# Optimization experiments

Measured on AMD Instinct MI355X. Metric: run time of the kernel, lower is better.

Reference implementation:

```python
"""One inference step (DEPTH layers) of a chunk-causal hybrid streaming encoder.

Each layer: pre-RMSNorm -> ONE combined input projection whose columns are split among
two parallel head groups reading the same normalised input:
  A) multi-scale causal pooling mixer (4 channel groups, trailing windows 2/4/8/16, mean minus
     token, per-group linear map, per-channel scale) times a SiLU gate,
  B) multi-head latent attention (low-rank q and kv, decoupled shared rotary key, per-head
     QK RMS-norm, block-causal chunk mask) times a SiLU gate;
branch outputs concatenated -> ONE output projection -> residual; then a Gemma-3n style
per-layer input embedding p[i] projected to D_MODEL, gated by sigmoid(gate(rmsnorm(residual))).

Inputs:
  x_prompt (BATCH, SEQ, D_MODEL), x_sample (DEC_BATCH, DEC_SEQ, D_MODEL)
  cache_ckv   (DEPTH, DEC_BATCH, PAST_LEN, KV_RANK)   normalised kv latent of past frames
  cache_krope (DEPTH, DEC_BATCH, PAST_LEN, D_ROPE)    normalised, rotated shared rope key
  state_pool  (DEPTH, DEC_BATCH, POOL_HIST, D_POOL)   last 15 pooling-branch input rows
  p_prompt (DEPTH, BATCH, SEQ, D_PLE), p_sample (DEPTH, DEC_BATCH, DEC_SEQ, D_PLE)
  followed by the per-layer weights (leading DEPTH axis).
Returns the tuple
  (y_prompt (BATCH, SEQ, D_MODEL), y_sample (DEC_BATCH, DEC_SEQ, D_MODEL),
   new_ckv_prompt (DEPTH, BATCH, SEQ, KV_RANK), new_krope_prompt (DEPTH, BATCH, SEQ, D_ROPE),
   new_pool_prompt (DEPTH, BATCH, POOL_HIST, D_POOL),
   new_ckv_sample (DEPTH, DEC_BATCH, DEC_SEQ, KV_RANK), new_krope_sample (DEPTH, DEC_BATCH, DEC_SEQ, D_ROPE),
   new_pool_sample (DEPTH, DEC_BATCH, POOL_HIST, D_POOL)).
"""
import jax, jax.numpy as jnp
from jax import lax

D_MODEL = 2048
BATCH = 4
SEQ = 2048
DEPTH = 1
DEC_BATCH = 32
DEC_SEQ = 16
PAST_LEN = 2048

CHUNK = 64
Q_BLOCK = 128
D_MIX = D_MODEL
D_POOL = D_MIX // 2
POOL_WINDOWS = (2, 4, 8, 16)
N_POOL_GROUPS = len(POOL_WINDOWS)
POOL_GROUP = D_POOL // N_POOL_GROUPS
POOL_HIST = max(POOL_WINDOWS) - 1
N_HEADS = 8
D_NOPE = 128
D_ROPE = 64
D_V = 128
D_MLA = N_HEADS * D_V
Q_RANK = D_MODEL // 4
KV_RANK = D_MODEL // 8
D_PLE = 256
ROPE_THETA = 10000.0
EPS = 1e-6
ATTN_SCALE = (D_NOPE + D_ROPE) ** -0.5
NEG_INF = -1e30
D_IN = 2 * D_POOL + Q_RANK + KV_RANK + D_ROPE + D_MLA
SPLIT_IDX = (D_POOL, 2 * D_POOL, 2 * D_POOL + Q_RANK, 2 * D_POOL + Q_RANK + KV_RANK,
             2 * D_POOL + Q_RANK + KV_RANK + D_ROPE)


def rms_norm(x, g):
    xf = x.astype(jnp.float32)
    y = xf * lax.rsqrt(jnp.mean(xf * xf, axis=-1, keepdims=True) + EPS)
    return (y * g.astype(jnp.float32)).astype(x.dtype)


def rope_angles(pos):
    inv = ROPE_THETA ** (-(jnp.arange(0, D_ROPE, 2, dtype=jnp.float32) / D_ROPE))
    ang = pos.astype(jnp.float32)[:, None] * inv[None, :]
    return jnp.cos(ang), jnp.sin(ang)


def apply_rope(x, cos, sin):
    xf = x.astype(jnp.float32)
    x1, x2 = xf[..., :D_ROPE // 2], xf[..., D_ROPE // 2:]
    return jnp.concatenate([x1 * cos - x2 * sin, x2 * cos + x1 * sin], axis=-1).astype(x.dtype)


def multiscale_pool(u_hist, u, pos0, w_pool, pool_scale):
    B, T, C = u.shape
    ucat = jnp.concatenate([u_hist, u], axis=1).astype(jnp.float32)
    cs = jnp.concatenate([jnp.zeros((B, 1, C), jnp.float32), jnp.cumsum(ucat, axis=1)], axis=1)
    end = cs[:, POOL_HIST + 1:]
    pos = pos0 + jnp.arange(T)
    means = []
    for gi, w in enumerate(POOL_WINDOWS):
        sl = slice(gi * POOL_GROUP, (gi + 1) * POOL_GROUP)
        start = cs[:, POOL_HIST + 1 - w:POOL_HIST + 1 - w + T, sl]
        cnt = jnp.minimum(pos + 1, w).astype(jnp.float32)[None, :, None]
        means.append((end[..., sl] - start) / cnt)
    d = (jnp.concatenate(means, axis=-1) - u.astype(jnp.float32)).astype(u.dtype)
    d = d.reshape(B, T, N_POOL_GROUPS, POOL_GROUP)
    out = jnp.einsum('btgc,gcd->btgd', d, w_pool).reshape(B, T, C)
    return out * pool_scale


def chunk_causal_attention(q_nope, q_rope, k_nope, k_rope, v, q_pos, k_pos):
    B, T, H, _ = q_nope.shape
    blk = Q_BLOCK if T % Q_BLOCK == 0 else T
    nb = T // blk
    k_chunk = k_pos // CHUNK

    def to_blocks(a):
        return jnp.moveaxis(a.reshape((B, nb, blk) + a.shape[2:]), 1, 0)

    def one_block(args):
        qn, qr, qp = args
        s = (jnp.einsum('bqhd,bkhd->bhqk', qn, k_nope).astype(jnp.float32)
             + jnp.einsum('bqhr,bkr->bhqk', qr, k_rope).astype(jnp.float32)) * ATTN_SCALE
        mask = k_chunk[None, :] <= (qp // CHUNK)[:, None]
        s = jnp.where(mask[None, None], s, NEG_INF)
        pr = jax.nn.softmax(s, axis=-1).astype(v.dtype)
        return jnp.einsum('bhqk,bkhd->bqhd', pr, v)

    out = lax.map(one_block, (to_blocks(q_nope), to_blocks(q_rope), q_pos.reshape(nb, blk)))
    return jnp.moveaxis(out, 0, 1).reshape(B, T, H, D_V)


def hybrid_layer(x, p, pool_hist, ckv_hist, krope_hist, norm_g, w_in, q_norm_g, w_uq, kv_norm_g,
                 w_ukv, q_nope_g, q_rope_g, k_nope_g, k_rope_g, w_pool, pool_scale, w_out,
                 ple_norm_g, w_ple_gate, b_ple_gate, w_ple):
    B, T, _ = x.shape
    pos0 = ckv_hist.shape[1]
    xn = rms_norm(x, norm_g)
    u, g_pool, c_q, c_kv, k_r, g_mla = jnp.split(xn @ w_in, SPLIT_IDX, axis=-1)
    pool_out = multiscale_pool(pool_hist, u, pos0, w_pool, pool_scale) * jax.nn.silu(g_pool)
    new_pool = jnp.concatenate([pool_hist, u], axis=1)[:, -POOL_HIST:]
    q_pos = pos0 + jnp.arange(T)
    cos, sin = rope_angles(q_pos)
    q = (rms_norm(c_q, q_norm_g) @ w_uq).reshape(B, T, N_HEADS, D_NOPE + D_ROPE)
    q_nope = rms_norm(q[..., :D_NOPE], q_nope_g)
    q_rope = apply_rope(rms_norm(q[..., D_NOPE:], q_rope_g), cos[:, None], sin[:, None])
    ckv_new = rms_norm(c_kv, kv_norm_g)
    krope_new = apply_rope(rms_norm(k_r, k_rope_g), cos, sin)
    ckv_all = jnp.concatenate([ckv_hist, ckv_new], axis=1)
    krope_all = jnp.concatenate([krope_hist, krope_new], axis=1)
    S = ckv_all.shape[1]
    kv = (ckv_all @ w_ukv).reshape(B, S, N_HEADS, D_NOPE + D_V)
    k_nope = rms_norm(kv[..., :D_NOPE], k_nope_g)
    v = kv[..., D_NOPE:]
    attn = chunk_causal_attention(q_nope, q_rope, k_nope, krope_all, v, q_pos, jnp.arange(S))
    mla_out = attn.reshape(B, T, D_MLA) * jax.nn.silu(g_mla)
    h = x + jnp.concatenate([pool_out, mla_out], axis=-1) @ w_out
    gate = jax.nn.sigmoid(rms_norm(h, ple_norm_g) @ w_ple_gate + b_ple_gate)
    y = h + gate * (p @ w_ple)
    return y, ckv_new, krope_new, new_pool


def setup_inputs(seed: int = 0) -> dict:
    key = jax.random.key(seed)
    ks = jax.random.split(key, 32)
    f32 = jnp.float32

    def nrm(k, shape, scale=1.0):
        return jax.random.normal(k, shape, f32) * scale

    def gain(k, n):
        return 1.0 + 0.1 * jax.random.normal(k, (DEPTH, n), f32)

    return {
        'x_prompt': nrm(ks[0], (BATCH, SEQ, D_MODEL)),
        'x_sample': nrm(ks[1], (DEC_BATCH, DEC_SEQ, D_MODEL)),
        'cache_ckv': nrm(ks[2], (DEPTH, DEC_BATCH, PAST_LEN, KV_RANK)),
        'cache_krope': nrm(ks[3], (DEPTH, DEC_BATCH, PAST_LEN, D_ROPE)),
        'state_pool': nrm(ks[4], (DEPTH, DEC_BATCH, POOL_HIST, D_POOL)),
        'p_prompt': nrm(ks[5], (DEPTH, BATCH, SEQ, D_PLE)),
        'p_sample': nrm(ks[6], (DEPTH, DEC_BATCH, DEC_SEQ, D_PLE)),
        'norm_g': gain(ks[7], D_MODEL),
        'w_in': nrm(ks[8], (DEPTH, D_MODEL, D_IN), D_MODEL ** -0.5),
        'q_norm_g': gain(ks[9], Q_RANK),
        'w_uq': nrm(ks[10], (DEPTH, Q_RANK, N_HEADS * (D_NOPE + D_ROPE)), Q_RANK ** -0.5),
        'kv_norm_g': gain(ks[11], KV_RANK),
        'w_ukv': nrm(ks[12], (DEPTH, KV_RANK, N_HEADS * (D_NOPE + D_V)), KV_RANK ** -0.5),
        'q_nope_g': gain(ks[13], D_NOPE),
        'q_rope_g': gain(ks[14], D_ROPE),
        'k_nope_g': gain(ks[15], D_NOPE),
        'k_rope_g': gain(ks[16], D_ROPE),
        'w_pool': nrm(ks[17], (DEPTH, N_POOL_GROUPS, POOL_GROUP, POOL_GROUP), POOL_GROUP ** -0.5),
        'pool_scale': gain(ks[18], D_POOL),
        'w_out': nrm(ks[19], (DEPTH, D_MIX, D_MODEL), D_MIX ** -0.5),
        'ple_norm_g': gain(ks[20], D_MODEL),
        'w_ple_gate': nrm(ks[21], (DEPTH, D_MODEL, D_MODEL), D_MODEL ** -0.5),
        'b_ple_gate': nrm(ks[22], (DEPTH, D_MODEL), 0.01),
        'w_ple': nrm(ks[23], (DEPTH, D_PLE, D_MODEL), D_PLE ** -0.5),
    }


def reference(x_prompt, x_sample, cache_ckv, cache_krope, state_pool, p_prompt, p_sample,
              norm_g, w_in, q_norm_g, w_uq, kv_norm_g, w_ukv, q_nope_g, q_rope_g, k_nope_g,
              k_rope_g, w_pool, pool_scale, w_out, ple_norm_g, w_ple_gate, b_ple_gate, w_ple):
    yp, ys = x_prompt, x_sample
    B, dt = x_prompt.shape[0], x_prompt.dtype
    ckv_p, kr_p, pool_p, ckv_s, kr_s, pool_s = [], [], [], [], [], []
    for i in range(DEPTH):
        w = (norm_g[i], w_in[i], q_norm_g[i], w_uq[i], kv_norm_g[i], w_ukv[i], q_nope_g[i],
             q_rope_g[i], k_nope_g[i], k_rope_g[i], w_pool[i], pool_scale[i], w_out[i],
             ple_norm_g[i], w_ple_gate[i], b_ple_gate[i], w_ple[i])
        yp, c1, k1, s1 = hybrid_layer(
            yp, p_prompt[i], jnp.zeros((B, POOL_HIST, D_POOL), dt),
            jnp.zeros((B, 0, KV_RANK), dt), jnp.zeros((B, 0, D_ROPE), dt), *w)
        ys, c2, k2, s2 = hybrid_layer(ys, p_sample[i], state_pool[i], cache_ckv[i], cache_krope[i], *w)
        ckv_p.append(c1); kr_p.append(k1); pool_p.append(s1)
        ckv_s.append(c2); kr_s.append(k2); pool_s.append(s2)
    return (yp, ys, jnp.stack(ckv_p), jnp.stack(kr_p), jnp.stack(pool_p),
            jnp.stack(ckv_s), jnp.stack(kr_s), jnp.stack(pool_s))
```

## Files before the change

kernel.hip:

```cpp
#include <hip/hip_runtime.h>
#include <hip/hip_bf16.h>
#include <cstdio>
#include <cstdint>

#ifndef DUP_PHASE
#define DUP_PHASE -1
#endif
#ifndef MK_N_LAUNCHES
#define MK_N_LAUNCHES 1
#endif

#define LAS __attribute__((address_space(3)))
#define GAS __attribute__((address_space(1)))
typedef unsigned short bf16_t;
typedef short bf16x8 __attribute__((ext_vector_type(8)));
typedef short s16x4 __attribute__((ext_vector_type(4)));
typedef float f32x4 __attribute__((ext_vector_type(4)));
typedef float f32x16 __attribute__((ext_vector_type(16)));
typedef unsigned u32x4 __attribute__((ext_vector_type(4)));
typedef unsigned u32x2 __attribute__((ext_vector_type(2)));
typedef float f32x2_t __attribute__((ext_vector_type(2)));
typedef __bf16 bf16x2_t __attribute__((ext_vector_type(2)));

constexpr int DM = 2048, NBATCH = 4, SEQ = 2048, DBATCH = 32, DSEQ = 16, PAST = 2048;
constexpr int MP = NBATCH * SEQ, MS = DBATCH * DSEQ, MT = MP + MS;
constexpr int DPOOL = 1024, NHEAD = 8, DNOPE = 128, DROPE = 64, DV = 128, QRANK = 512, KVRANK = 256, DPLE = 256;
constexpr int DQK = DNOPE + DROPE;
constexpr int DIN = 3904, DINP = 4096;
constexpr int SKV_S = PAST + DSEQ;
constexpr int POOLH = 15;
constexpr int MZ = 9216;
constexpr float EPS = 1e-6f;
constexpr float C2 = 0.07216878364870322f * 1.4426950408889634f;
constexpr size_t O_Y = 0, O_CKVP = 17825792, O_KRP = 19922944, O_POOLP = 20447232, O_CKVS = 20508672, O_KRS = 20639744, O_POOLS = 20672512;

constexpr size_t MiB = 1u << 20;
constexpr size_t WS_CTL = 0, CTL_ZERO_BYTES = 128 * 1024;
constexpr size_t WS_WIN = 1 * MiB;
constexpr size_t WS_WUQ = 17 * MiB;
constexpr size_t WS_WUKV = 18 * MiB + MiB / 2;
constexpr size_t WS_WPOOL = 19 * MiB + MiB / 2;
constexpr size_t WS_WOUT = 20 * MiB;
constexpr size_t WS_WGATE = 28 * MiB;
constexpr size_t WS_WPLE = 36 * MiB;
constexpr size_t WS_COS = 37 * MiB;
constexpr size_t WS_SIN = 37 * MiB + MiB / 2;
constexpr size_t WS_SSQCQ = 38 * MiB;
constexpr size_t WS_SSQH = 38 * MiB + MiB / 2;
constexpr size_t WS_CKVN = 39 * MiB;
constexpr size_t WS_KRN = 43 * MiB + MiB / 2;
constexpr size_t WS_PBF = 45 * MiB;
constexpr size_t WS_XN = 49 * MiB + MiB / 2;
constexpr size_t WS_KRB = 227 * MiB;
constexpr int CKVT_LD = 2080; constexpr size_t CKVT_B = (size_t)KVRANK * CKVT_LD * 2; constexpr int NBT_A = 20;
constexpr size_t OB_CKVB = 0, OB_CKVT = (size_t)DBATCH * CKVT_B;
static_assert(2 * (size_t)DBATCH * CKVT_B <= (size_t)MT * DM * 4, "cache copies fit in the y region of d_out");
constexpr int NB_EARLY = 0;
constexpr size_t WS_UBF = 83 * MiB + MiB / 2;
constexpr size_t WS_CQ = 101 * MiB + MiB / 2;
constexpr size_t WS_MIX = WS_UBF;
constexpr size_t WS_SGP = 117 * MiB + MiB / 2;
constexpr size_t WS_Z = 134 * MiB + MiB / 2;
constexpr size_t WS_PV = WS_SGP;
constexpr size_t WS_SGM = 152 * MiB + MiB / 2;
constexpr size_t WS_QCAT = 169 * MiB + MiB / 2;
constexpr size_t WS_KCAT = 195 * MiB;
constexpr size_t WS_HBF = WS_QCAT;
constexpr size_t WS_V = 211 * MiB;
constexpr size_t WS_END = 256 * MiB;
static_assert(WS_MIX + (size_t)MT * DM * 2 <= WS_SGP && WS_PV + (size_t)MT * DM * 2 <= WS_SGM && WS_HBF + (size_t)MT * DM * 2 <= WS_V && WS_END <= 256 * MiB, "d_ws map");
static_assert(WS_KRB + (size_t)DBATCH * PAST * DROPE * 2 <= WS_END && WS_V + 16 * MiB <= WS_KRB, "d_ws map (cache copies)");

constexpr int RING_BYTES = 131072;
constexpr int SCR_OFF = RING_BYTES;
constexpr int SCR_BYTES = 16384;
constexpr int MISC_OFF = SCR_OFF + SCR_BYTES;
constexpr int LDS_BYTES = 151552;

#define LDS_WAIT() asm volatile("s_waitcnt lgkmcnt(0)" ::: "memory")
#define VM_WAIT() asm volatile("s_waitcnt vmcnt(0)" ::: "memory")
#define WG_BAR() do { asm volatile("s_waitcnt lgkmcnt(0)" ::: "memory"); __builtin_amdgcn_s_barrier(); asm volatile("" ::: "memory"); } while (0)
#define SBAR() __builtin_amdgcn_sched_barrier(0)
__device__ __forceinline__ unsigned cvtpk(float lo, float hi) { f32x2_t v = {lo, hi}; bf16x2_t b = __builtin_convertvector(v, bf16x2_t); return __builtin_bit_cast(unsigned, b); }
__device__ __forceinline__ u32x4 pack8(f32x4 a, f32x4 b) { u32x4 w; w.x = cvtpk(a[0], a[1]); w.y = cvtpk(a[2], a[3]); w.z = cvtpk(b[0], b[1]); w.w = cvtpk(b[2], b[3]); return w; }
typedef __amdgpu_buffer_rsrc_t rsrc_t;
__device__ __forceinline__ rsrc_t make_rsrc(const void* p, unsigned bytes) { return __builtin_amdgcn_make_buffer_rsrc(const_cast<void*>(p), 0, bytes, 0x00020000); }
__device__ __forceinline__ void st16_wt(rsrc_t r, unsigned byteoff, u32x4 v) { __builtin_amdgcn_raw_buffer_store_b128(v, r, byteoff, 0, 16); }
__device__ __forceinline__ void st16_wt(rsrc_t r, unsigned byteoff, f32x4 v) { __builtin_amdgcn_raw_buffer_store_b128(__builtin_bit_cast(u32x4, v), r, byteoff, 0, 16); }
__device__ __forceinline__ float bf2f(unsigned short h) { return __uint_as_float((unsigned)h << 16); }
__device__ __forceinline__ float silu_f(float v) { return v / (1.f + __expf(-v)); }
__device__ __forceinline__ float sigmoid_f(float v) { return 1.f / (1.f + __expf(-v)); }
__device__ __forceinline__ float wave_sum(float v) {
#pragma unroll
    for (int o = 1; o < 64; o <<= 1) v += __shfl_xor(v, o);
    return v;
}
__device__ __forceinline__ int lane_id() { int l; asm volatile("v_mbcnt_lo_u32_b32 %0, -1, 0\n\tv_mbcnt_hi_u32_b32 %0, -1, %0" : "=v"(l)); return l; }
#define TIDX(wv) (((wv) << 6) | lane_id())
__device__ __forceinline__ int row_pos(int row) { return row < MP ? (row & (SEQ - 1)) : PAST + ((row - MP) & (DSEQ - 1)); }

#define AS4 __attribute__((address_space(4)))
__device__ __forceinline__ const float* arg_in(int k) {
    const char AS4* p = (const char AS4*)__builtin_amdgcn_kernarg_segment_ptr(); int off = k * 8; asm volatile("" : "+s"(off));
    return *(const float* const AS4*)(p + off);
}
#define AIN(k) arg_in(k)

namespace pg8 {
constexpr int BM = 256, BK = 64, HALF = 128, HTB = HALF * BK * 2, STAGE_BYTES = 8 * HTB, NXCD = 8, WGM = 8;
__host__ __device__ __forceinline__ int lds_byte(int r, int c) { const int st = (r >> 4) * 2 + (c >> 5), rr = r & 15, cc = c & 31, ob = rr * 64 + cc * 2; return st * 1024 + (ob ^ (((ob >> 9) & 1) << 5)); }
__host__ __device__ __forceinline__ void stage_rc(int b, int& R, int& C) { const int st = b / 1024, sb = b % 1024, swz = sb ^ (((sb >> 9) & 1) << 5); R = (st >> 1) * 16 + swz / 64; C = (st & 1) * 32 + (swz % 64) / 2; }
__host__ __device__ __forceinline__ int perm32(int rho) { const int n = rho >> 4, i = rho & 15; return 8 * (i >> 2) + 4 * n + (i & 3); }

struct Unit { const char* A; const char* B; int lda, ldb, nt, type, row0, pn, half, slice, uid; };
__device__ __forceinline__ void grid_map(int L, int nM, int nN, int& pm, int& pn) {
    const int nwg = nM * nN; int wgid = L; { const int q = nwg / NXCD, r = nwg % NXCD, xcd = wgid % NXCD, off = wgid / NXCD; wgid = (xcd < r ? xcd * (q + 1) : r * (q + 1) + (xcd - r) * q) + off; }
    const int nig = WGM * nN, gid = wgid / nig, fm = gid * WGM, gsz = (nM - fm) < WGM ? (nM - fm) : WGM;
    pm = fm + ((wgid % nig) % gsz); pn = (wgid % nig) / gsz;
}

template <class Sched, class Epi>
__device__ __forceinline__ void gemm_phase(LAS unsigned char* lds, LAS unsigned char* scr, const Sched& S, const Epi& E, int wv) {
    const int wid = wv, lane = lane_id(), tid = (wv << 6) | lane, wr = wid >> 2, wc = wid & 3, fr = lane & 15, fq = lane >> 4;
    Unit cur, nxt; int ui = 0;
    if (!S.get(0, cur)) return;
    int RA[2], RB[2], CC[2];
#pragma unroll
    for (int i = 0; i < 2; ++i) { int R, C; stage_rc(tid * 16 + i * 8192, R, C); RA[i] = R * 2; RB[i] = ((R & ~31) + perm32(R & 31)) * 2; CC[i] = C * 2; }
    unsigned voffA[2], voffB[2], nvA[2], nvB[2];
#pragma unroll
    for (int i = 0; i < 2; ++i) { voffA[i] = (unsigned)(RA[i] * cur.lda + CC[i]); voffB[i] = (unsigned)(RB[i] * cur.ldb + CC[i]); }
    const size_t kstep = (size_t)(BK * 2);
    unsigned hA = cur.half ? 0u : (unsigned)(HALF * cur.lda * 2), hB = (unsigned)(HALF * cur.ldb * 2);
    const unsigned ldsw = (unsigned)wid * 1024u;
    const int aoff = lds_byte(wr * 64 + fr, fq * 8), boff = lds_byte(wc * 32 + fr, fq * 8);
#define PG8_SA(b, h) (((b) * 2 + (h)) * HTB)
#define PG8_SB(b, h) ((4 + (b) * 2 + (h)) * HTB)
#define PG8_STAGE(bufoff, gbase, voff) do { _Pragma("unroll") for (int _i = 0; _i < 2; ++_i) \
        __builtin_amdgcn_global_load_lds((const unsigned*)((const char*)(gbase) + (voff)[_i]), (LAS unsigned*)(lds + (bufoff) + ldsw + _i * 8192), 16, 0, 0); } while (0)
#define PG8_LDA(dst, b, h) do { _Pragma("unroll") for (int m = 0; m < 4; ++m) _Pragma("unroll") for (int k = 0; k < 2; ++k) dst[m][k] = *(const LAS bf16x8*)(lds + PG8_SA(b, h) + aoff + m * 2048 + k * 1024); } while (0)
#define PG8_LDB(dst, b, h) do { _Pragma("unroll") for (int n = 0; n < 2; ++n) _Pragma("unroll") for (int k = 0; k < 2; ++k) dst[n][k] = *(const LAS bf16x8*)(lds + PG8_SB(b, h) + boff + n * 2048 + k * 1024); } while (0)
#define PG8_MMA(ai, bj, At, Bt) do { __builtin_amdgcn_s_setprio(1); _Pragma("unroll") for (int m = 0; m < 4; ++m) _Pragma("unroll") for (int n = 0; n < 2; ++n) _Pragma("unroll") for (int k = 0; k < 2; ++k) \
        acc[ai][bj][m][n] = __builtin_amdgcn_mfma_f32_16x16x32_bf16(Bt[n][k], At[m][k], acc[ai][bj][m][n], 0, 0, 0); __builtin_amdgcn_s_setprio(0); } while (0)
#define PG8_WAIT_V(n) asm volatile("s_waitcnt vmcnt(" #n ")" ::: "memory")
#define PG8_WAIT_L(n) asm volatile("s_waitcnt lgkmcnt(" #n ")" ::: "memory")
#define PG8_BAR __builtin_amdgcn_s_barrier()
#define PG8_SCHED __builtin_amdgcn_sched_barrier(0)
    f32x4 acc[2][2][4][2];
    { int fr_e = fr, fq_e = fq; asm volatile("" : "+v"(fr_e), "+v"(fq_e)); E.init(acc, cur, wr, wc, fr_e, fq_e); }
    bf16x8 At[4][2], B0[2][2], B1[2][2];
    const char* cA = cur.A; const char* cB = cur.B;
    int rot = ((S.c & 7) * cur.nt) >> 3, nrot = 0;
    S.a_ready(cur, wid);
    { const size_t k0 = (size_t)rot * kstep, k1 = (size_t)((rot + 1) & (cur.nt - 1)) * kstep;
    PG8_STAGE(PG8_SB(0, 0), cB + k0, voffB); PG8_STAGE(PG8_SB(0, 1), cB + hB + k0, voffB); PG8_STAGE(PG8_SA(0, 0), cA + k0, voffA); PG8_STAGE(PG8_SA(0, 1), cA + hA + k0, voffA);
    if (wr == 1) PG8_BAR;
    PG8_WAIT_V(2); PG8_BAR;
    PG8_STAGE(PG8_SB(1, 0), cB + k1, voffB); PG8_STAGE(PG8_SA(1, 0), cA + k1, voffA); PG8_STAGE(PG8_SB(1, 1), cB + hB + k1, voffB); }
    PG8_WAIT_V(6); PG8_BAR;
    for (;;) {
        const bool has_next = S.get(ui + 1, nxt);
        if (!has_next) nxt = cur;
#pragma unroll
        for (int i = 0; i < 2; ++i) { nvA[i] = (unsigned)(RA[i] * nxt.lda + CC[i]); nvB[i] = (unsigned)(RB[i] * nxt.ldb + CC[i]); }
        const unsigned nhA = nxt.half ? 0u : (unsigned)(HALF * nxt.lda * 2), nhB = (unsigned)(HALF * nxt.ldb * 2);
        const char* nA = nxt.A; const char* nB = nxt.B; nrot = ((S.c & 7) * nxt.nt) >> 3; const int nmask = nxt.nt - 1;
        int nt = __builtin_amdgcn_readfirstlane(cur.nt); asm volatile("" : "+s"(nt));
        const bool full = !cur.half;
        for (int t = 0; t < nt; t += 2) {
            const bool last = (t == nt - 2);
            if (last && has_next) S.a_ready(nxt, wid);
            const size_t o1 = (size_t)((t + 1 + rot) & (nt - 1)) * kstep;
            const size_t o2 = (size_t)(last ? (nrot & nmask) : ((t + 2 + rot) & (nt - 1))) * kstep, o3 = (size_t)(last ? ((nrot + 1) & nmask) : ((t + 3 + rot) & (nt - 1))) * kstep;
            const char* a1 = cA + o1;
            const char* a2 = (last ? nA : cA) + o2; const char* b2 = (last ? nB : cB) + o2;
            const char* a3 = (last ? nA : cA) + o3; const char* b3 = (last ? nB : cB) + o3;
            const unsigned hA2 = last ? nhA : hA, hB2 = last ? nhB : hB;
            unsigned vA2[2], vB2[2];
#pragma unroll
            for (int i = 0; i < 2; ++i) { vA2[i] = last ? nvA[i] : voffA[i]; vB2[i] = last ? nvB[i] : voffB[i]; }
            PG8_LDB(B0, 0, 0); PG8_LDB(B1, 0, 1); PG8_SCHED; PG8_LDA(At, 0, 0); PG8_STAGE(PG8_SA(1, 1), a1 + hA, voffA);
            PG8_WAIT_V(8); PG8_WAIT_L(0); PG8_BAR; PG8_MMA(0, 0, At, B0); PG8_MMA(0, 1, At, B1); PG8_BAR; PG8_SCHED;
            if (full) PG8_LDA(At, 0, 1);
            PG8_STAGE(PG8_SB(0, 0), b2, vB2); PG8_STAGE(PG8_SB(0, 1), b2 + hB2, vB2); PG8_STAGE(PG8_SA(0, 0), a2, vA2);
            PG8_WAIT_V(8); PG8_WAIT_L(0); PG8_BAR; if (full) { PG8_MMA(1, 0, At, B0); PG8_MMA(1, 1, At, B1); } PG8_BAR; PG8_SCHED;
            PG8_LDB(B0, 1, 0); PG8_LDB(B1, 1, 1); PG8_SCHED; PG8_LDA(At, 1, 0); PG8_STAGE(PG8_SA(0, 1), a2 + hA2, vA2);
            PG8_WAIT_V(8); PG8_WAIT_L(0); PG8_BAR; PG8_MMA(0, 0, At, B0); PG8_MMA(0, 1, At, B1); PG8_BAR; PG8_SCHED;
            if (full) PG8_LDA(At, 1, 1);
            PG8_STAGE(PG8_SB(1, 0), b3, vB2); PG8_STAGE(PG8_SB(1, 1), b3 + hB2, vB2); PG8_STAGE(PG8_SA(1, 0), a3, vA2);
            PG8_WAIT_V(8); PG8_WAIT_L(0); PG8_BAR; if (full) { PG8_MMA(1, 0, At, B0); PG8_MMA(1, 1, At, B1); } PG8_BAR; PG8_SCHED;
        }
        if (wr == 0) PG8_BAR;
        bool run_epi = true;
        if constexpr (Sched::SPLITK) {
            if (cur.slice >= 0) {
                constexpr int NSLICE = 4; constexpr unsigned SLABB = HALF * BM * 4;
                float* sl = S.slab(cur); const rsrc_t rs = make_rsrc(sl, NSLICE * SLABB); const unsigned lo = (unsigned)(wid * 16 * 64 + lane) * 16u;
#pragma unroll
                for (int bj = 0; bj < 2; ++bj)
#pragma unroll
                    for (int m = 0; m < 4; ++m)
#pragma unroll
                        for (int n = 0; n < 2; ++n) st16_wt(rs, (unsigned)cur.slice * SLABB + lo + (unsigned)(bj * 8 + m * 2 + n) * 1024u, acc[0][bj][m][n]);
                asm volatile("s_waitcnt vmcnt(0)" ::: "memory");
                PG8_BAR; asm volatile("" ::: "memory");
                volatile LAS unsigned* TK = (volatile LAS unsigned*)(lds + MISC_OFF) + 27;
                if (wid == 0 && lane == 0) { const unsigned old = __hip_atomic_fetch_add(S.ticket(cur), 1u, __ATOMIC_RELAXED, __HIP_MEMORY_SCOPE_AGENT);
                    if (old == NSLICE - 1) { __builtin_amdgcn_fence(__ATOMIC_ACQUIRE, "agent"); asm volatile("s_waitcnt vmcnt(0)" ::: "memory"); }
                    *TK = old; }
                asm volatile("s_waitcnt lgkmcnt(0)" ::: "memory"); PG8_BAR; asm volatile("" ::: "memory");
                run_epi = (*TK == NSLICE - 1);
                if (run_epi) {
#pragma unroll
                    for (int sp = 0; sp < NSLICE; ++sp) if (sp != cur.slice) { const char* ob = (const char*)sl + (size_t)sp * SLABB + lo;
#pragma unroll
                        for (int bj = 0; bj < 2; ++bj)
#pragma unroll
                            for (int m = 0; m < 4; ++m)
#pragma unroll
                                for (int n = 0; n < 2; ++n) acc[0][bj][m][n] += *(const f32x4*)(ob + (bj * 8 + m * 2 + n) * 1024); }
                }
                asm volatile("s_waitcnt lgkmcnt(0)" ::: "memory"); PG8_BAR; asm volatile("" ::: "memory");
            }
        }
        if (run_epi) {
        { int fr_e = fr, fq_e = fq; asm volatile("" : "+v"(fr_e), "+v"(fq_e));
          E(acc, cur, wr, wc, fr_e, fq_e, scr); }
        S.done(cur, wid);
        }
        if (!has_next) break;
        { int fr_e = fr, fq_e = fq; asm volatile("" : "+v"(fr_e), "+v"(fq_e)); E.init(acc, nxt, wr, wc, fr_e, fq_e); }
        cur = nxt; cA = nA; cB = nB; hA = nhA; hB = nhB; rot = nrot; ++ui;
#pragma unroll
        for (int i = 0; i < 2; ++i) { voffA[i] = nvA[i]; voffB[i] = nvB[i]; }
        if (wr == 1) PG8_BAR;
    }
    PG8_WAIT_V(0);
    PG8_BAR;
#undef PG8_SA
#undef PG8_SB
#undef PG8_STAGE
#undef PG8_LDA
#undef PG8_LDB
#undef PG8_MMA
#undef PG8_WAIT_V
#undef PG8_WAIT_L
#undef PG8_BAR
#undef PG8_SCHED
}

typedef f32x4 Acc[2][2][4][2];
__device__ __forceinline__ void acc_zero(Acc& acc) {
#pragma unroll
    for (int a = 0; a < 2; ++a)
#pragma unroll
        for (int b = 0; b < 2; ++b)
#pragma unroll
            for (int m = 0; m < 4; ++m)
#pragma unroll
                for (int n = 0; n < 2; ++n) acc[a][b][m][n] = (f32x4){0.f, 0.f, 0.f, 0.f};
}
#define EPI_INIT_ZERO __device__ __forceinline__ void init(Acc& acc, const Unit&, int, int, int, int) const { acc_zero(acc); }
template <int NG>
__device__ __forceinline__ void xwave_rowsum(float (&p)[NG][2][4], LAS unsigned char* scr, int wr, int wc, int fr, int fq) {
    LAS float* red = (LAS float*)scr;
    if (fq == 0) {
#pragma unroll
        for (int gq = 0; gq < NG; ++gq)
#pragma unroll
            for (int ai = 0; ai < 2; ++ai)
#pragma unroll
                for (int m = 0; m < 4; ++m) red[gq * 1024 + (ai * HALF + wr * 64 + m * 16 + fr) * 4 + wc] = p[gq][ai][m];
    }
    WG_BAR();
#pragma unroll
    for (int gq = 0; gq < NG; ++gq)
#pragma unroll
        for (int ai = 0; ai < 2; ++ai)
#pragma unroll
            for (int m = 0; m < 4; ++m) { const f32x4 v = *(const LAS f32x4*)(red + gq * 1024 + (ai * HALF + wr * 64 + m * 16 + fr) * 4); p[gq][ai][m] = (v[0] + v[1]) + (v[2] + v[3]); }
    WG_BAR();
}
__device__ __forceinline__ float sq4(f32x4 v) { return (v[0] * v[0] + v[1] * v[1]) + (v[2] * v[2] + v[3] * v[3]); }
__device__ __forceinline__ float fq_sum(float s) { s += __shfl_xor(s, 16); s += __shfl_xor(s, 32); return s; }

struct EpiBf16 {
    EPI_INIT_ZERO
    bf16_t* O; int ldc; int wt;
    __device__ __forceinline__ void operator()(Acc& acc, const Unit& u, int wr, int wc, int fr, int fq, LAS unsigned char*) const {
        const int row0 = u.row0 + wr * 64 + fr, col0 = u.pn * BM + wc * 32 + 8 * fq;
        if (wt) { const rsrc_t rO = make_rsrc(O, (unsigned)MT * DM * 2);
#pragma unroll
            for (int ai = 0; ai < 2; ++ai) if (ai == 0 || !u.half)
#pragma unroll
                for (int m = 0; m < 4; ++m) { const unsigned off = (unsigned)((row0 + ai * HALF + m * 16) * ldc + col0) * 2u;
#pragma unroll
                    for (int bj = 0; bj < 2; ++bj) st16_wt(rO, off + bj * HALF * 2, pack8(acc[ai][bj][m][0], acc[ai][bj][m][1])); }
            return; }
#pragma unroll
        for (int ai = 0; ai < 2; ++ai) if (ai == 0 || !u.half)
#pragma unroll
            for (int m = 0; m < 4; ++m) { bf16_t* rp = O + (size_t)(row0 + ai * HALF + m * 16) * ldc + col0;
#pragma unroll
                for (int bj = 0; bj < 2; ++bj) *(u32x4*)(rp + bj * HALF) = pack8(acc[ai][bj][m][0], acc[ai][bj][m][1]); }
    }
};

struct EpiInProj {
    EPI_INIT_ZERO
    unsigned char* ws; float* out;
    __device__ __forceinline__ void operator()(Acc& acc, const Unit& u, int wr, int wc, int fr, int fq, LAS unsigned char* scr) const {
        const float* kvg = arg_in(11); const float* krg = arg_in(16);
        bf16_t* UBF = (bf16_t*)(ws + WS_UBF); bf16_t* SGP = (bf16_t*)(ws + WS_SGP); bf16_t* CQ = (bf16_t*)(ws + WS_CQ); bf16_t* CKVN = (bf16_t*)(ws + WS_CKVN); bf16_t* SGM = (bf16_t*)(ws + WS_SGM); bf16_t* KRN = (bf16_t*)(ws + WS_KRN);
        float* SSQCQ = (float*)(ws + WS_SSQCQ); const float* COS = (const float*)(ws + WS_COS); const float* SIN = (const float*)(ws + WS_SIN);
        const int row0 = u.row0 + wr * 64 + fr, cl = wc * 32 + 8 * fq, pn = u.pn;
        if (pn < 4) {
            const bool tail = (((u.row0 >> 8) & 7) == 7) || (u.row0 >= MP);
#pragma unroll
            for (int ai = 0; ai < 2; ++ai) if (ai == 0 || !u.half)
#pragma unroll
                for (int m = 0; m < 4; ++m) { const int row = row0 + ai * HALF + m * 16; bf16_t* rp = UBF + (size_t)row * DPOOL + pn * BM + cl;
#pragma unroll
                    for (int bj = 0; bj < 2; ++bj) *(u32x4*)(rp + bj * HALF) = pack8(acc[ai][bj][m][0], acc[ai][bj][m][1]);
                    if (tail) { float* dst = nullptr;
                        if (row < MP) { const int t = row & (SEQ - 1), b = row >> 11; if (t >= SEQ - POOLH) dst = out + O_POOLP + (size_t)(b * POOLH + t - (SEQ - POOLH)) * DPOOL; }
                        else { const int s = row - MP, b = s >> 4, t = s & 15; if (t >= 1) dst = out + O_POOLS + (size_t)(b * POOLH + t - 1) * DPOOL; }
                        if (dst) { dst += pn * BM + cl;
#pragma unroll
                            for (int bj = 0; bj < 2; ++bj) { *(f32x4*)(dst + bj * HALF) = acc[ai][bj][m][0]; *(f32x4*)(dst + bj * HALF + 4) = acc[ai][bj][m][1]; } } } }
        } else if (pn < 8 || (pn >= 11 && pn < 15)) {
            bf16_t* G0 = pn < 8 ? SGP + (pn - 4) * BM : SGM + (pn - 11) * BM;
#pragma unroll
            for (int ai = 0; ai < 2; ++ai) if (ai == 0 || !u.half)
#pragma unroll
                for (int m = 0; m < 4; ++m) { bf16_t* rp = G0 + (size_t)(row0 + ai * HALF + m * 16) * 1024 + cl;
#pragma unroll
                    for (int bj = 0; bj < 2; ++bj) { f32x4 a = acc[ai][bj][m][0], b = acc[ai][bj][m][1];
#pragma unroll
                        for (int j = 0; j < 4; ++j) { a[j] = silu_f(a[j]); b[j] = silu_f(b[j]); }
                        *(u32x4*)(rp + bj * HALF) = pack8(a, b); } }
        } else if (pn < 10) {
#pragma unroll
            for (int ai = 0; ai < 2; ++ai) if (ai == 0 || !u.half)
#pragma unroll
                for (int m = 0; m < 4; ++m) { const int row = row0 + ai * HALF + m * 16; bf16_t* rp = CQ + (size_t)row * QRANK + (pn - 8) * BM + cl; float s = 0.f;
#pragma unroll
                    for (int bj = 0; bj < 2; ++bj) { *(u32x4*)(rp + bj * HALF) = pack8(acc[ai][bj][m][0], acc[ai][bj][m][1]); s += sq4(acc[ai][bj][m][0]) + sq4(acc[ai][bj][m][1]); }
                    s = fq_sum(s);
                    if (fq == 0) SSQCQ[(size_t)row * 8 + (pn - 8) * 4 + wc] = s; }
        } else if (pn == 10) {
            float p[1][2][4];
#pragma unroll
            for (int ai = 0; ai < 2; ++ai) if (ai == 0 || !u.half)
#pragma unroll
                for (int m = 0; m < 4; ++m) { float s = 0.f;
#pragma unroll
                    for (int bj = 0; bj < 2; ++bj) s += sq4(acc[ai][bj][m][0]) + sq4(acc[ai][bj][m][1]);
                    p[0][ai][m] = fq_sum(s); }
            xwave_rowsum<1>(p, scr, wr, wc, fr, fq);
            f32x4 gv[2][2];
#pragma unroll
            for (int bj = 0; bj < 2; ++bj) { gv[bj][0] = *(const f32x4*)(kvg + bj * HALF + cl); gv[bj][1] = *(const f32x4*)(kvg + bj * HALF + cl + 4); }
#pragma unroll
            for (int ai = 0; ai < 2; ++ai) if (ai == 0 || !u.half)
#pragma unroll
                for (int m = 0; m < 4; ++m) { const int row = row0 + ai * HALF + m * 16; const float r = 1.0f / sqrtf(p[0][ai][m] * (1.f / KVRANK) + EPS);
                    float* dst = (row < MP ? out + O_CKVP + (size_t)row * KVRANK : out + O_CKVS + (size_t)(row - MP) * KVRANK) + cl; bf16_t* rp = CKVN + (size_t)row * KVRANK + cl;
#pragma unroll
                    for (int bj = 0; bj < 2; ++bj) { const f32x4 a = acc[ai][bj][m][0] * r * gv[bj][0], b = acc[ai][bj][m][1] * r * gv[bj][1];
                        *(f32x4*)(dst + bj * HALF) = a; *(f32x4*)(dst + bj * HALF + 4) = b; *(u32x4*)(rp + bj * HALF) = pack8(a, b); } }
        } else {
            if (wc == 0) {
                f32x4 g1[2], g2[2];
#pragma unroll
                for (int n = 0; n < 2; ++n) { g1[n] = *(const f32x4*)(krg + 8 * fq + 4 * n); g2[n] = *(const f32x4*)(krg + 32 + 8 * fq + 4 * n); }
#pragma unroll
                for (int ai = 0; ai < 2; ++ai) if (ai == 0 || !u.half)
#pragma unroll
                    for (int m = 0; m < 4; ++m) { const int row = row0 + ai * HALF + m * 16; float s = 0.f;
#pragma unroll
                        for (int n = 0; n < 2; ++n) s += sq4(acc[ai][0][m][n]) + sq4(acc[ai][1][m][n]);
                        s = fq_sum(s); const float r = 1.0f / sqrtf(s * (1.f / DROPE) + EPS); const int pos = row_pos(row);
                        float* dst = (row < MP ? out + O_KRP + (size_t)row * DROPE : out + O_KRS + (size_t)(row - MP) * DROPE) + 8 * fq; bf16_t* rp = KRN + (size_t)row * DROPE + 8 * fq;
                        f32x4 o1[2], o2[2];
#pragma unroll
                        for (int n = 0; n < 2; ++n) { const f32x4 cs = *(const f32x4*)(COS + pos * 32 + 8 * fq + 4 * n), sn = *(const f32x4*)(SIN + pos * 32 + 8 * fq + 4 * n);
                            const f32x4 y1 = acc[ai][0][m][n] * r * g1[n], y2 = acc[ai][1][m][n] * r * g2[n]; o1[n] = y1 * cs - y2 * sn; o2[n] = y2 * cs + y1 * sn; }
                        *(f32x4*)(dst) = o1[0]; *(f32x4*)(dst + 4) = o1[1]; *(f32x4*)(dst + 32) = o2[0]; *(f32x4*)(dst + 36) = o2[1];
                        *(u32x4*)(rp) = pack8(o1[0], o1[1]); *(u32x4*)(rp + 32) = pack8(o2[0], o2[1]); }
            }
        }
    }
};

struct EpiQ {
    EPI_INIT_ZERO
    unsigned char* ws; const float* gqn; const float* gkn; const float* gqr;
    __device__ __forceinline__ void operator()(Acc& acc, const Unit& u, int wr, int wc, int fr, int fq, LAS unsigned char* scr) const {
        bf16_t* QCAT = (bf16_t*)(ws + WS_QCAT); const float* SSQCQ = (const float*)(ws + WS_SSQCQ); const float* COS = (const float*)(ws + WS_COS); const float* SIN = (const float*)(ws + WS_SIN);
        const int row0 = u.row0 + wr * 64 + fr, pn = u.pn;
        { f32x4 sa[2][4], sb[2][4];
#pragma unroll
          for (int ai = 0; ai < 2; ++ai) if (ai == 0 || !u.half)
#pragma unroll
              for (int m = 0; m < 4; ++m) { const float* sp = SSQCQ + (size_t)(row0 + ai * HALF + m * 16) * 8; sa[ai][m] = *(const f32x4*)sp; sb[ai][m] = *(const f32x4*)(sp + 4); }
#pragma unroll
          for (int ai = 0; ai < 2; ++ai) if (ai == 0 || !u.half)
#pragma unroll
              for (int m = 0; m < 4; ++m) { const f32x4 a = sa[ai][m], b = sb[ai][m];
                const float rq = 1.0f / sqrtf((((a[0] + a[1]) + (a[2] + a[3])) + ((b[0] + b[1]) + (b[2] + b[3]))) * (1.f / QRANK) + EPS);
#pragma unroll
                for (int bj = 0; bj < 2; ++bj)
#pragma unroll
                    for (int n = 0; n < 2; ++n) acc[ai][bj][m][n] *= rq; }
          asm volatile("" ::: "memory"); }
        if (pn < 4) {
            float p[2][2][4];
#pragma unroll
            for (int bj = 0; bj < 2; ++bj)
#pragma unroll
                for (int ai = 0; ai < 2; ++ai) if (ai == 0 || !u.half)
#pragma unroll
                    for (int m = 0; m < 4; ++m) p[bj][ai][m] = fq_sum(sq4(acc[ai][bj][m][0]) + sq4(acc[ai][bj][m][1]));
            xwave_rowsum<2>(p, scr, wr, wc, fr, fq);
            const int d0 = wc * 32 + 8 * fq; f32x4 gg[2];
#pragma unroll
            for (int n = 0; n < 2; ++n) gg[n] = *(const f32x4*)(gqn + d0 + 4 * n) * *(const f32x4*)(gkn + d0 + 4 * n) * C2;
#pragma unroll
            for (int ai = 0; ai < 2; ++ai) if (ai == 0 || !u.half)
#pragma unroll
                for (int m = 0; m < 4; ++m) { const int row = row0 + ai * HALF + m * 16;
#pragma unroll
                    for (int bj = 0; bj < 2; ++bj) { const float rn = 1.0f / sqrtf(p[bj][ai][m] * (1.f / DNOPE) + EPS);
                        *(u32x4*)(QCAT + (size_t)row * (NHEAD * DQK) + (2 * pn + bj) * DQK + d0) = pack8(acc[ai][bj][m][0] * rn * gg[0], acc[ai][bj][m][1] * rn * gg[1]); } }
        } else {
            const int hd = 4 * (pn - 4) + wc; f32x4 g1[2], g2[2];
#pragma unroll
            for (int n = 0; n < 2; ++n) { g1[n] = *(const f32x4*)(gqr + 8 * fq + 4 * n) * C2; g2[n] = *(const f32x4*)(gqr + 32 + 8 * fq + 4 * n) * C2; }
#pragma unroll
            for (int ai = 0; ai < 2; ++ai) if (ai == 0 || !u.half)
#pragma unroll
                for (int m = 0; m < 4; ++m) { const int row = row0 + ai * HALF + m * 16; float s = 0.f;
#pragma unroll
                    for (int n = 0; n < 2; ++n) s += sq4(acc[ai][0][m][n]) + sq4(acc[ai][1][m][n]);
                    s = fq_sum(s); const float r = 1.0f / sqrtf(s * (1.f / DROPE) + EPS); const int pos = row_pos(row);
                    f32x4 o1[2], o2[2];
#pragma unroll
                    for (int n = 0; n < 2; ++n) { const f32x4 cs = *(const f32x4*)(COS + pos * 32 + 8 * fq + 4 * n), sn = *(const f32x4*)(SIN + pos * 32 + 8 * fq + 4 * n);
                        const f32x4 y1 = acc[ai][0][m][n] * r * g1[n], y2 = acc[ai][1][m][n] * r * g2[n]; o1[n] = y1 * cs - y2 * sn; o2[n] = y2 * cs + y1 * sn; }
                    bf16_t* rp = QCAT + (size_t)row * (NHEAD * DQK) + hd * DQK + DNOPE + 8 * fq;
                    *(u32x4*)(rp) = pack8(o1[0], o1[1]); *(u32x4*)(rp + 32) = pack8(o2[0], o2[1]); }
        }
    }
};

struct EpiKV {
    EPI_INIT_ZERO
    unsigned char* ws;
    __device__ __forceinline__ void operator()(Acc& acc, const Unit& u, int wr, int wc, int fr, int fq, LAS unsigned char* scr) const {
        bf16_t* KCAT = (bf16_t*)(ws + WS_KCAT); bf16_t* V = (bf16_t*)(ws + WS_V);
        const int row0 = u.row0 + wr * 64 + fr, d0 = wc * 32 + 8 * fq, hd = u.pn;
        float p[1][2][4];
#pragma unroll
        for (int ai = 0; ai < 2; ++ai) if (ai == 0 || !u.half)
#pragma unroll
            for (int m = 0; m < 4; ++m) p[0][ai][m] = fq_sum(sq4(acc[ai][0][m][0]) + sq4(acc[ai][0][m][1]));
        xwave_rowsum<1>(p, scr, wr, wc, fr, fq);
#pragma unroll
        for (int ai = 0; ai < 2; ++ai) if (ai == 0 || !u.half)
#pragma unroll
            for (int m = 0; m < 4; ++m) { const int row = row0 + ai * HALF + m * 16; const float rk = 1.0f / sqrtf(p[0][ai][m] * (1.f / DNOPE) + EPS);
                *(u32x4*)(KCAT + (size_t)row * (NHEAD * DNOPE) + hd * DNOPE + d0) = pack8(acc[ai][0][m][0] * rk, acc[ai][0][m][1] * rk);
                *(u32x4*)(V + (size_t)row * (NHEAD * DV) + hd * DV + d0) = pack8(acc[ai][1][m][0], acc[ai][1][m][1]); }
    }
};

struct EpiOut {
    const float* xp; const float* xs; float* Y; unsigned char* ws;
    __device__ __forceinline__ void init(Acc& acc, const Unit& u, int wr, int wc, int fr, int fq) const {
        const int row0 = u.row0 + wr * 64 + fr, col0 = u.pn * BM + wc * 32 + 8 * fq;
#pragma unroll
        for (int ai = 0; ai < 2; ++ai)
#pragma unroll
            for (int m = 0; m < 4; ++m) { const int row = row0 + ai * HALF + m * 16; const float* xr = (row < MP ? xp + (size_t)row * DM : xs + (size_t)(row - MP) * DM) + col0;
#pragma unroll
                for (int bj = 0; bj < 2; ++bj) { if (ai == 0 || !u.half) { acc[ai][bj][m][0] = *(const f32x4*)(xr + bj * HALF); acc[ai][bj][m][1] = *(const f32x4*)(xr + bj * HALF + 4); }
                                                 else { acc[ai][bj][m][0] = (f32x4){0.f, 0.f, 0.f, 0.f}; acc[ai][bj][m][1] = (f32x4){0.f, 0.f, 0.f, 0.f}; } } }
    }
    __device__ __forceinline__ void operator()(Acc& acc, const Unit& u, int wr, int wc, int fr, int fq, LAS unsigned char* scr) const {
        float* SSQH = (float*)(ws + WS_SSQH); const rsrc_t rH = make_rsrc(ws + WS_HBF, (unsigned)MT * DM * 2);
        const int row0 = u.row0 + wr * 64 + fr, col0 = u.pn * BM + wc * 32 + 8 * fq;
        float p[1][2][4];
#pragma unroll
        for (int ai = 0; ai < 2; ++ai) if (ai == 0 || !u.half)
#pragma unroll
            for (int m = 0; m < 4; ++m) { const int row = row0 + ai * HALF + m * 16; float s = 0.f;
#pragma unroll
                for (int bj = 0; bj < 2; ++bj) { const f32x4 a = acc[ai][bj][m][0], b = acc[ai][bj][m][1];
                    const unsigned eo = (unsigned)(row * DM + col0 + bj * HALF);
                    st16_wt(rH, eo * 2u, pack8(a, b)); s += sq4(a) + sq4(b); }
                p[0][ai][m] = fq_sum(s); }
        xwave_rowsum<1>(p, scr, wr, wc, fr, fq);
        if (wc == 0 && fq == 0) {
#pragma unroll
            for (int ai = 0; ai < 2; ++ai) if (ai == 0 || !u.half)
#pragma unroll
                for (int m = 0; m < 4; ++m) __hip_atomic_store(SSQH + (size_t)(row0 + ai * HALF + m * 16) * 8 + u.pn, p[0][ai][m], __ATOMIC_RELAXED, __HIP_MEMORY_SCOPE_AGENT);
        }
    }
};

struct EpiGate {
    EPI_INIT_ZERO
    float* Y; unsigned char* ws; const float* bias;
    __device__ __forceinline__ void operator()(Acc& acc, const Unit& u, int wr, int wc, int fr, int fq, LAS unsigned char*) const {
        const bf16_t* PV = (const bf16_t*)(ws + WS_PV); const bf16_t* HB = (const bf16_t*)(ws + WS_HBF); const float* SSQH = (const float*)(ws + WS_SSQH);
        const int row0 = u.row0 + wr * 64 + fr, col0 = u.pn * BM + wc * 32 + 8 * fq;
        f32x4 bv[2][2];
#pragma unroll
        for (int bj = 0; bj < 2; ++bj) { bv[bj][0] = *(const f32x4*)(bias + col0 + bj * HALF); bv[bj][1] = *(const f32x4*)(bias + col0 + bj * HALF + 4); }
#pragma unroll
        for (int ai = 0; ai < 2; ++ai) if (ai == 0 || !u.half)
#pragma unroll
            for (int m = 0; m < 4; ++m) { const int row = row0 + ai * HALF + m * 16; const f32x4 sa = *(const f32x4*)(SSQH + (size_t)row * 8), sb = *(const f32x4*)(SSQH + (size_t)row * 8 + 4);
                const float rh = 1.0f / sqrtf((((sa[0] + sa[1]) + (sa[2] + sa[3])) + ((sb[0] + sb[1]) + (sb[2] + sb[3]))) * (1.f / DM) + EPS);
#pragma unroll
                for (int bj = 0; bj < 2; ++bj) { float* yp = Y + (size_t)row * DM + col0 + bj * HALF; const u32x4 pw = *(const u32x4*)(PV + (size_t)row * DM + col0 + bj * HALF);
                    const u32x4 hw = *(const u32x4*)(HB + (size_t)row * DM + col0 + bj * HALF);
                    f32x4 h0 = {__uint_as_float(hw.x << 16), __uint_as_float(hw.x & 0xffff0000u), __uint_as_float(hw.y << 16), __uint_as_float(hw.y & 0xffff0000u)};
                    f32x4 h1 = {__uint_as_float(hw.z << 16), __uint_as_float(hw.z & 0xffff0000u), __uint_as_float(hw.w << 16), __uint_as_float(hw.w & 0xffff0000u)}; const f32x4 g0 = acc[ai][bj][m][0] * rh + bv[bj][0], g1 = acc[ai][bj][m][1] * rh + bv[bj][1];
                    h0[0] += sigmoid_f(g0[0]) * __uint_as_float(pw.x << 16); h0[1] += sigmoid_f(g0[1]) * __uint_as_float(pw.x & 0xffff0000u);
                    h0[2] += sigmoid_f(g0[2]) * __uint_as_float(pw.y << 16); h0[3] += sigmoid_f(g0[3]) * __uint_as_float(pw.y & 0xffff0000u);
                    h1[0] += sigmoid_f(g1[0]) * __uint_as_float(pw.z << 16); h1[1] += sigmoid_f(g1[1]) * __uint_as_float(pw.z & 0xffff0000u);
                    h1[2] += sigmoid_f(g1[2]) * __uint_as_float(pw.w << 16); h1[3] += sigmoid_f(g1[3]) * __uint_as_float(pw.w & 0xffff0000u);
                    *(f32x4*)yp = h0; *(f32x4*)(yp + 4) = h1; }
                if (m & 1) asm volatile("" ::: "memory"); }
    }
};

struct SchedP1 { const char* ws; int c, G;
    static constexpr bool SPLITK = false;
    __device__ __forceinline__ float* slab(const Unit&) const { return nullptr; }
    __device__ __forceinline__ unsigned* ticket(const Unit&) const { return nullptr; }
    __device__ __forceinline__ void a_ready(const Unit&, int) const {}
    __device__ __forceinline__ void done(const Unit&, int) const {}
    __device__ __forceinline__ bool get(int i, Unit& u) const {
        constexpr int NF = 32 * 16, NH = 4 * 16; int nf = (NF - c + G - 1) / G; nf = nf < 0 ? 0 : nf;
        u.lda = DM; u.ldb = DM; u.nt = DM / BK; u.type = 0; u.slice = -1; u.uid = 0;
        if (i < nf) { int pm, pn; grid_map(c + i * G, 32, 16, pm, pn); u.row0 = pm * BM; u.pn = pn; u.half = 0; }
        else { const int t = c + (i - nf) * G; if (t >= NH) return false; u.row0 = MP + (t >> 4) * HALF; u.pn = t & 15; u.half = 1; }
        u.A = ws + WS_XN + (size_t)u.row0 * DM * 2; u.B = ws + WS_WIN + (size_t)u.pn * BM * DM * 2; return true; }
};
struct SchedP2 { const char* ws; int c, G;
    static constexpr bool SPLITK = false;
    __device__ __forceinline__ float* slab(const Unit&) const { return nullptr; }
    __device__ __forceinline__ unsigned* ticket(const Unit&) const { return nullptr; }
    __device__ __forceinline__ void a_ready(const Unit&, int) const {}
    __device__ __forceinline__ void done(const Unit&, int) const {}
    __device__ __forceinline__ bool get(int i, Unit& u) const {
        int L = c + i * G, pm, pn; u.half = 0; u.slice = -1; u.uid = 0;
        if (L < 204) { grid_map(L, 34, 6, pm, pn); u.type = 0; u.lda = QRANK; u.ldb = QRANK; u.nt = QRANK / BK; u.row0 = pm * BM; u.pn = pn;
            u.A = ws + WS_CQ + (size_t)u.row0 * QRANK * 2; u.B = ws + WS_WUQ + (size_t)pn * BM * QRANK * 2; return true; }
        L -= 204;
        if (L < 256) { grid_map(L, 32, 8, pm, pn); u.type = 1; u.lda = KVRANK; u.ldb = KVRANK; u.nt = KVRANK / BK; u.row0 = pm * BM; u.pn = pn;
            u.A = ws + WS_CKVN + (size_t)u.row0 * KVRANK * 2; u.B = ws + WS_WUKV + (size_t)pn * BM * KVRANK * 2; return true; }
        L -= 256;
        if (L < 144) { grid_map(L, 36, 4, pm, pn); u.type = 2; u.lda = DPOOL; u.ldb = 256; u.nt = 4; u.row0 = pm * BM; u.pn = pn;
            u.A = ws + WS_UBF + ((size_t)u.row0 * DPOOL + pn * 256) * 2; u.B = ws + WS_WPOOL + (size_t)pn * BM * 256 * 2; return true; }
        return false; }
};
struct EpiP2 { unsigned char* ws;
    EPI_INIT_ZERO
    __device__ __forceinline__ void operator()(Acc& acc, const Unit& u, int wr, int wc, int fr, int fq, LAS unsigned char* scr) const {
        if (u.type == 0) { const EpiQ q{ws, arg_in(13), arg_in(15), arg_in(14)}; q(acc, u, wr, wc, fr, fq, scr); }
        else if (u.type == 1) { const EpiKV kv{ws}; kv(acc, u, wr, wc, fr, fq, scr); }
        else { const EpiBf16 z{(bf16_t*)(ws + WS_Z), DPOOL, 0}; z(acc, u, wr, wc, fr, fq, scr); } }
};

struct SchedP45 { const char* ws; unsigned* cnt; int c, G, stream;
    static constexpr bool SPLITK = true;
    __device__ __forceinline__ bool warm(const Unit&) const { return false; }
    __device__ __forceinline__ int panel_of(const Unit& u) const { return u.row0 < MP ? (u.row0 >> 8) : 32 + ((u.row0 - MP) >> 7); }
    __device__ __forceinline__ float* slab(const Unit& u) const { return (float*)(ws + (u.type == 0 ? WS_SGM : WS_V)) + (size_t)u.uid * (4 * HALF * BM); }
    __device__ __forceinline__ unsigned* ticket(const Unit& u) const { return cnt + 64 * ((u.type == 0 ? 38 : 70) + u.uid); }
    __device__ __forceinline__ bool get(int i, Unit& u) const {
        constexpr int NF = 32 * 8, NS = 32 * 4, NH = 32; int pm = 0, pn = 0, type, row0, half = 0, slice = -1, uid = 0; bool ok = true;
        int nf = (NF - c + G - 1) / G; nf = nf < 0 ? 0 : nf; int ns = (NS - c + G - 1) / G; ns = ns < 0 ? 0 : ns;
        const int c2 = (c + G - (128 % G)) % G; int ns2 = (NS - c2 + G - 1) / G; ns2 = ns2 < 0 ? 0 : ns2;
        if (stream == 1) {
            if (i < 2 * nf) { grid_map(c + (i >> 1) * G, 32, 8, pm, pn); type = (i & 1) ? 1 : 0; row0 = pm * BM; }
            else if (i - 2 * nf < ns) { const int j = c + (i - 2 * nf) * G; type = 0; uid = j >> 2; slice = j & 3; row0 = MP + (uid >> 3) * HALF; pn = uid & 7; half = 1; }
            else { const int t = c2 + (i - 2 * nf - ns) * G; ok = t < NH; type = 1; row0 = MP + ((t >> 3) & 3) * HALF; pn = t & 7; half = 1; }
        } else {
            type = 2;
            if (i < nf) { grid_map(c + i * G, 32, 8, pm, pn); row0 = pm * BM; }
            else { const int j = c2 + (i - nf) * G; ok = j < NS; uid = (j >> 2) & 31; slice = j & 3; row0 = MP + (uid >> 3) * HALF; pn = uid & 7; half = 1; }
        }
        const bool ple = type == 1; const int ld = ple ? DPLE : DM; const int nt = slice >= 0 ? 8 : ld / BK; const size_t koff = slice >= 0 ? (size_t)slice * 8 * BK * 2 : 0;
        u.type = type; u.row0 = row0; u.pn = pn; u.half = half; u.slice = slice; u.uid = uid; u.lda = ld; u.ldb = ld; u.nt = nt;
        u.A = ws + (ple ? WS_PBF : (type == 0 ? WS_MIX : WS_HBF)) + (size_t)row0 * ld * 2 + koff;
        u.B = ws + (ple ? WS_WPLE : (type == 0 ? WS_WOUT : WS_WGATE)) + (size_t)pn * BM * ld * 2 + koff;
        return ok; }
    __device__ __forceinline__ void a_ready(const Unit& u, int wid) const {
        if (u.type != 2) return;
        if (wid == 0) {
            unsigned* p1 = cnt + 64 * panel_of(u); unsigned* p2 = cnt + 64 * 37; const unsigned need2 = u.half ? 32u : 0u; unsigned sp = 0;
            while ((unsigned)__builtin_amdgcn_readfirstlane(__hip_atomic_load(p1, __ATOMIC_RELAXED, __HIP_MEMORY_SCOPE_AGENT)) < 8u ||
                   (unsigned)__builtin_amdgcn_readfirstlane(__hip_atomic_load(p2, __ATOMIC_RELAXED, __HIP_MEMORY_SCOPE_AGENT)) < need2) { __builtin_amdgcn_s_sleep(2); if (++sp > (1u << 24)) break; }
            __builtin_amdgcn_fence(__ATOMIC_ACQUIRE, "agent");
            asm volatile("s_waitcnt vmcnt(0)" ::: "memory");
        }
        asm volatile("" ::: "memory"); __builtin_amdgcn_s_barrier(); asm volatile("" ::: "memory");
    }
    __device__ __forceinline__ void done(const Unit& u, int wid) const {
        if (u.type == 2 || (u.type == 1 && !u.half)) return;
        asm volatile("s_waitcnt vmcnt(0)" ::: "memory");
        __builtin_amdgcn_s_barrier(); asm volatile("" ::: "memory");
        if (wid == 0 && lane_id() == 0) __hip_atomic_fetch_add(cnt + 64 * (u.type == 1 ? 37 : panel_of(u)), 1u, __ATOMIC_RELAXED, __HIP_MEMORY_SCOPE_AGENT);
    }
};
struct EpiP45 { unsigned char* ws; float* out;
    __device__ __forceinline__ void init(Acc& acc, const Unit& u, int wr, int wc, int fr, int fq) const {
        if (u.type == 0 && u.slice <= 0) { const EpiOut o{arg_in(0), arg_in(1), out + O_Y, ws}; o.init(acc, u, wr, wc, fr, fq); } else acc_zero(acc); }
    __device__ __forceinline__ void operator()(Acc& acc, const Unit& u, int wr, int wc, int fr, int fq, LAS unsigned char* scr) const {
        if (u.type == 0) { const EpiOut o{nullptr, nullptr, out + O_Y, ws}; o(acc, u, wr, wc, fr, fq, scr); }
        else if (u.type == 1) { const EpiBf16 e{(bf16_t*)(ws + WS_PV), DM, u.half}; e(acc, u, wr, wc, fr, fq, scr); }
        else { const EpiGate g{out + O_Y, ws, arg_in(22)}; g(acc, u, wr, wc, fr, fq, scr); } }
};
}

struct Args { const float* in[24]; float* out; unsigned char* ws; int ph_lo, ph_hi, li, pad; };
enum { I_XP = 0, I_XS, I_CCKV, I_CKR, I_SPOOL, I_PP, I_PS, I_NORMG, I_WIN, I_QNG, I_WUQ, I_KVNG, I_WUKV, I_QNOPEG, I_QROPEG, I_KNOPEG, I_KROPEG, I_WPOOL, I_PSCALE, I_WOUT, I_PLENG, I_WGATE, I_BGATE, I_WPLE };


__device__ __forceinline__ void cache_item(const float* W, bf16_t* CB, bf16_t* CT, int k0, int n0, LAS float* scr, int lane, bool doB, bool doT) {
    float tv[32];
#pragma unroll
    for (int i = 0; i < 32; ++i) tv[i] = W[(size_t)(k0 + 2 * i + (lane >> 5)) * KVRANK + n0 + (lane & 31)];
#pragma unroll
    for (int i = 0; i < 32; ++i) scr[(2 * i + (lane >> 5)) * 33 + (lane & 31)] = tv[i];
    LDS_WAIT(); asm volatile("" ::: "memory");
    const int kb0 = k0 >> 5, s0 = n0 >> 4;
#pragma unroll
    for (int c = 0; c < 4; ++c) { const int kbl = c >> 1, sl = c & 1;
        if (doB) { const LAS float* p = scr + (kbl * 32 + (lane & 31)) * 33 + sl * 16 + 8 * (lane >> 5);
          u32x4 o; o.x = cvtpk(p[0], p[1]); o.y = cvtpk(p[2], p[3]); o.z = cvtpk(p[4], p[5]); o.w = cvtpk(p[6], p[7]);
          *(u32x4*)(CB + ((size_t)((kb0 + kbl) * 16 + s0 + sl) * 64 + lane) * 8) = o; }
        if (doT) { const LAS float* p = scr + (kbl * 32 + 8 * (lane >> 4)) * 33 + sl * 16 + (lane & 15);
          u32x4 o; o.x = cvtpk(p[0 * 33], p[1 * 33]); o.y = cvtpk(p[2 * 33], p[3 * 33]); o.z = cvtpk(p[4 * 33], p[5 * 33]); o.w = cvtpk(p[6 * 33], p[7 * 33]);
          *(u32x4*)(CT + ((size_t)((kb0 + kbl) * 16 + s0 + sl) * 64 + lane) * 8) = o; } }
    LDS_WAIT(); asm volatile("" ::: "memory");
}
__device__ __forceinline__ bf16_t* ckvb_base(float* out, int b) { return (bf16_t*)((unsigned char*)out + OB_CKVB + (size_t)b * CKVT_B); }
__device__ __forceinline__ bf16_t* ckvt_base(float* out, int b) { return (bf16_t*)((unsigned char*)out + OB_CKVT + (size_t)b * CKVT_B); }

__device__ __forceinline__ void transpose_item(const float* W, int N, bf16_t* WT, int ldt, int k0, int n0, int drow0, const float* kgain, LAS float* scr, int lane) {
    float tv[32];
#pragma unroll
    for (int i = 0; i < 32; ++i) tv[i] = W[(size_t)(k0 + 2 * i + (lane >> 5)) * N + n0 + (lane & 31)];
    if (kgain) {
#pragma unroll
        for (int i = 0; i < 32; ++i) tv[i] *= kgain[k0 + 2 * i + (lane >> 5)]; }
#pragma unroll
    for (int i = 0; i < 32; ++i) scr[(2 * i + (lane >> 5)) * 33 + (lane & 31)] = tv[i];
    LDS_WAIT(); asm volatile("" ::: "memory");
    const int c = lane & 7;
#pragma unroll
    for (int j = 0; j < 4; ++j) { const int n = (lane >> 3) + 8 * j; const LAS float* s = scr + (8 * c) * 33 + n;
        u32x4 o; o.x = cvtpk(s[0 * 33], s[1 * 33]); o.y = cvtpk(s[2 * 33], s[3 * 33]); o.z = cvtpk(s[4 * 33], s[5 * 33]); o.w = cvtpk(s[6 * 33], s[7 * 33]);
        *(u32x4*)(WT + (size_t)(drow0 + n) * ldt + k0 + 8 * c) = o; }
    LDS_WAIT(); asm volatile("" ::: "memory");
}

__device__ __forceinline__ void p0_prologue(const Args& a, LAS unsigned char* lds, int vcu, int G, int wv, int part) {
    const int lane = lane_id(), wave = wv, tid = (wv << 6) | lane;
    LAS float* scr = (LAS float*)(lds + wave * 16384);
    const int gw = vcu * 8 + wave, NGW = G * 8;
    unsigned char* ws = a.ws;
    bf16_t* Win_t = (bf16_t*)(ws + WS_WIN);
    const int gt = vcu * 512 + tid, NGT = G * 512;
    if (part == 0) {
        constexpr int I_IN = 32 * 122;
        { const float* W = AIN(I_WIN);
          for (int r = gw; r < I_IN; r += NGW) { const int kb = r / 122, nb = r % 122, n0 = 32 * nb; const int d = n0 < 2816 ? n0 : (n0 == 2816 ? 3840 : (n0 == 2848 ? 3968 : n0 - 64));
              transpose_item(W, DIN, Win_t, DM, 64 * kb, n0, d, nullptr, scr, lane); } }
        {
            bf16_t* XN = (bf16_t*)(ws + WS_XN); const float* gp = AIN(I_NORMG); const float* xp = AIN(I_XP); const float* xs = AIN(I_XS);
            for (int m = gw; m < MT; m += NGW) {
                const float* xr = (m < MP ? xp + (size_t)m * DM : xs + (size_t)(m - MP) * DM) + 4 * lane;
                f32x4 v[8]; float sm = 0.f;
#pragma unroll
                for (int j = 0; j < 8; ++j) { v[j] = *(const f32x4*)(xr + 256 * j); sm += pg8::sq4(v[j]); }
                const float r = 1.0f / sqrtf(wave_sum(sm) * (1.f / DM) + EPS);
#pragma unroll
                for (int j = 0; j < 8; ++j) { const f32x4 gv = *(const f32x4*)(gp + 4 * lane + 256 * j); const f32x4 o = v[j] * r * gv;
                    u32x2 w; w.x = cvtpk(o[0], o[1]); w.y = cvtpk(o[2], o[3]); *(u32x2*)(XN + (size_t)m * DM + 4 * lane + 256 * j) = w; }
            }
        }
        {
            float* COS = (float*)(ws + WS_COS); float* SIN = (float*)(ws + WS_SIN);
            for (int i = tid * G + vcu; i < SKV_S * 32; i += 512 * G) { const int pos = i >> 5, fi = i & 31; const float inv = (float)exp(-(double)fi * (1.0 / 32.0) * 9.210340371976184); const float ang = (float)pos * inv;
                float sv, cv; sincosf(ang, &sv, &cv); COS[i] = cv; SIN[i] = sv; }
        }
        {
            for (int i = gt; i < 192 * (DM / 8); i += NGT) { const int rr = i >> 8, c = (i & 255) * 8; const int row = 3840 + (rr < 96 ? 32 + rr : 160 + (rr - 96));
                *(u32x4*)(Win_t + (size_t)row * DM + c) = (u32x4){0u, 0u, 0u, 0u}; }
        }
        return;
    }
    bf16_t* Wuq_t = (bf16_t*)(ws + WS_WUQ); bf16_t* Wukv_t = (bf16_t*)(ws + WS_WUKV); bf16_t* Wpool_t = (bf16_t*)(ws + WS_WPOOL);
    bf16_t* Wout_t = (bf16_t*)(ws + WS_WOUT); bf16_t* Wgate_t = (bf16_t*)(ws + WS_WGATE); bf16_t* Wple_t = (bf16_t*)(ws + WS_WPLE);
    constexpr int I_UQ = 8 * 48, I_UKV = 4 * 64, I_POOL = 4 * 4 * 8, I_OUT = 32 * 64, I_GATE = 32 * 64, I_PLE = 4 * 64;
    constexpr int NITEMS = I_UQ + I_UKV + I_POOL + I_OUT + I_GATE + I_PLE;
    static_assert(NITEMS == 5120, "chunk map");
    unsigned* cctr = (unsigned*)(ws + WS_CTL) + 11776 + 64 * a.li;
    volatile LAS unsigned* MISCp = (volatile LAS unsigned*)(lds + MISC_OFF);
    for (;;) {
        if (tid == 0) MISCp[23] = __hip_atomic_fetch_add(cctr, 1u, __ATOMIC_RELAXED, __HIP_MEMORY_SCOPE_AGENT);
        __syncthreads();
        const int ch = (int)MISCp[23];
        __syncthreads();
        if (ch >= 852 + NBT_A * 32) break;
        if (ch >= 852) { const int item = (ch - 852) * 8 + wave, bb = item >> 8, kbk = (item & 255) >> 3, nb = item & 7;
            cache_item(AIN(I_CCKV) + (size_t)bb * PAST * KVRANK, ckvb_base(a.out, bb), ckvt_base(a.out, bb), 64 * kbk, 32 * nb, scr, lane, true, true); continue; }
        if (ch < 640) {
            int r = ch * 8 + wave;
            if (r < I_UQ) { const int kb = r / 48, nb = r % 48, n0 = 32 * nb, h = n0 / DQK, j0 = n0 % DQK;
                const int d = j0 < 128 ? h * 128 + j0 : 1024 + 256 * (h >> 2) + 32 * (h & 3) + (j0 == 160 ? 128 : 0);
                transpose_item(AIN(I_WUQ), NHEAD * DQK, Wuq_t, QRANK, 64 * kb, n0, d, AIN(I_QNG), scr, lane); continue; } r -= I_UQ;
            if (r < I_UKV) { const int kb = r / 64, nb = r % 64; transpose_item(AIN(I_WUKV), 2048, Wukv_t, KVRANK, 64 * kb, 32 * nb, 32 * nb, nullptr, scr, lane); continue; } r -= I_UKV;
            if (r < I_POOL) { const int gq = r / 32, kb = (r % 32) / 8, nb = r % 8; transpose_item(AIN(I_WPOOL) + (size_t)gq * 65536, 256, Wpool_t, 256, 64 * kb, 32 * nb, gq * 256 + 32 * nb, nullptr, scr, lane); continue; } r -= I_POOL;
            if (r < I_OUT) { const int kb = r / 64, nb = r % 64; transpose_item(AIN(I_WOUT), DM, Wout_t, DM, 64 * kb, 32 * nb, 32 * nb, nullptr, scr, lane); continue; } r -= I_OUT;
            if (r < I_GATE) { const int kb = r / 64, nb = r % 64; transpose_item(AIN(I_WGATE), DM, Wgate_t, DM, 64 * kb, 32 * nb, 32 * nb, AIN(I_PLENG), scr, lane); continue; } r -= I_GATE;
            { const int kb = r / 64, nb = r % 64; transpose_item(AIN(I_WPLE), DM, Wple_t, DPLE, 64 * kb, 32 * nb, 32 * nb, nullptr, scr, lane); }
        } else if (ch < 708) {
            bf16_t* PBF = (bf16_t*)(ws + WS_PBF); const float* pp = AIN(I_PP); const float* ps = AIN(I_PS);
#pragma unroll
            for (int k = 0; k < 8; ++k) { const int i = (ch - 640) * 4096 + tid + k * 512, m = i >> 5, c = (i & 31) * 8; const float* src = (m < MP ? pp + (size_t)m * DPLE : ps + (size_t)(m - MP) * DPLE) + c;
                *(u32x4*)(PBF + (size_t)m * DPLE + c) = pack8(*(const f32x4*)src, *(const f32x4*)(src + 4)); }
        } else if (ch < 724) {
            bf16_t* UBF = (bf16_t*)(ws + WS_UBF); const float* sp = AIN(I_SPOOL);
#pragma unroll
            for (int k = 0; k < 8; ++k) { const int i = (ch - 708) * 4096 + tid + k * 512, rr = i >> 7, c = (i & 127) * 8; u32x4 w = {0u, 0u, 0u, 0u};
                if (rr < DBATCH * POOLH) { const float* src = sp + (size_t)rr * DPOOL + c; w = pack8(*(const f32x4*)src, *(const f32x4*)(src + 4)); }
                *(u32x4*)(UBF + (size_t)(MT + rr) * DPOOL + c) = w; }
        } else {
            const float* src = AIN(I_CKR) + (size_t)(ch - 724) * 32768; bf16_t* dst = (bf16_t*)(ws + WS_KRB) + (size_t)(ch - 724) * 32768;
#pragma unroll
            for (int k = 0; k < 8; ++k) { const int o = tid * 8 + k * 4096; *(u32x4*)(dst + o) = pack8(*(const f32x4*)(src + o), *(const f32x4*)(src + o + 4)); }
        }
    }
}

namespace pattn {
constexpr int KVBLK = 64, NW = 8, QBLK = 32;
constexpr int SHM_V = 16384, SHM_KN = 16384, SHM_KR = 8192;
constexpr int L_V = 0, L_KN = 2 * SHM_V, L_KR = L_KN + 2 * SHM_KN, L_WS = L_KR + 2 * SHM_KR, L_END = L_WS + NW * 64 * 4;
constexpr int LDQ = NHEAD * DQK, LDK = NHEAD * DNOPE, LDV = NHEAD * DV;
constexpr float THR = 4.0f;
#define KSWZ(row, colB) ((row) * 256 + ((colB) ^ (((row) & 7) << 4)))
#define RSWZ(row, colB) ((row) * 128 + ((colB) ^ (((row) & 7) << 4)))
__device__ __forceinline__ int crow(int r, int hi) { return (r & 3) + 8 * (r >> 2) + 4 * hi; }

__device__ __forceinline__ void partialSM(f32x16& p0, f32x16& p1, float& m_reg, float& alpha) {
    float pmax = p0[0];
#pragma unroll
    for (int r = 1; r < 16; ++r) pmax = fmaxf(pmax, p0[r]);
#pragma unroll
    for (int r = 0; r < 16; ++r) pmax = fmaxf(pmax, p1[r]);
    { auto rr = __builtin_amdgcn_permlane32_swap(__float_as_uint(pmax), __float_as_uint(pmax), false, false); pmax = fmaxf(__uint_as_float(rr[0]), __uint_as_float(rr[1])); }
    float mn;
    if (__builtin_expect(__all(pmax - m_reg <= THR), 1)) { mn = m_reg; alpha = 1.f; }
    else { mn = fmaxf(m_reg, pmax); alpha = __builtin_amdgcn_exp2f(m_reg - mn); m_reg = mn; }
#pragma unroll
    for (int r = 0; r < 16; ++r) p0[r] = p0[r] - mn;
#pragma unroll
    for (int r = 0; r < 16; ++r) p1[r] = p1[r] - mn;
#pragma unroll
    for (int r = 0; r < 16; ++r) p0[r] = __builtin_amdgcn_exp2f(p0[r]);
}
__device__ __forceinline__ void finishSM(f32x16& p0, f32x16& p1, float alpha, float& l_reg, bf16x8& pa0, bf16x8& pa1, bf16x8& pa2, bf16x8& pa3) {
#pragma unroll
    for (int r = 0; r < 16; ++r) p1[r] = __builtin_amdgcn_exp2f(p1[r]);
    float ps = 0;
#pragma unroll
    for (int r = 0; r < 16; ++r) ps += p0[r];
#pragma unroll
    for (int r = 0; r < 16; ++r) ps += p1[r];
    { auto rr = __builtin_amdgcn_permlane32_swap(__float_as_uint(ps), __float_as_uint(ps), false, false); ps = __uint_as_float(rr[0]) + __uint_as_float(rr[1]); }
    l_reg = l_reg * alpha + ps;
#define PK4(P, BASE, OUT) do { unsigned a0 = cvtpk(P[BASE + 0], P[BASE + 1]), a1 = cvtpk(P[BASE + 2], P[BASE + 3]);   \
    unsigned b0 = cvtpk(P[BASE + 4], P[BASE + 5]), b1 = cvtpk(P[BASE + 6], P[BASE + 7]);                              \
    auto r0 = __builtin_amdgcn_permlane32_swap(a0, b0, false, false); auto r1 = __builtin_amdgcn_permlane32_swap(a1, b1, false, false); \
    u32x4 w = {r0[0], r1[0], r0[1], r1[1]}; OUT = __builtin_bit_cast(bf16x8, w); } while (0)
    PK4(p0, 0, pa0); PK4(p0, 8, pa1); PK4(p1, 0, pa2); PK4(p1, 8, pa3);
#undef PK4
}
__device__ __forceinline__ void qkt(f32x16& p0, f32x16& p1, LAS const unsigned char* Kn, LAS const unsigned char* Kr, const bf16x8* qr, int r32, int hi) {
    p0 = f32x16{}; p1 = f32x16{};
#pragma unroll
    for (int d0 = 0; d0 < 8; ++d0) { const int cb = (d0 * 16 + hi * 8) * 2;
        const bf16x8 b0 = *(LAS const bf16x8*)(Kn + KSWZ(r32, cb)); const bf16x8 b1 = *(LAS const bf16x8*)(Kn + KSWZ(32 + r32, cb));
        p0 = __builtin_amdgcn_mfma_f32_32x32x16_bf16(b0, qr[d0], p0, 0, 0, 0); p1 = __builtin_amdgcn_mfma_f32_32x32x16_bf16(b1, qr[d0], p1, 0, 0, 0); }
#pragma unroll
    for (int d0 = 0; d0 < 4; ++d0) { const int cb = (d0 * 16 + hi * 8) * 2;
        const bf16x8 b0 = *(LAS const bf16x8*)(Kr + RSWZ(r32, cb)); const bf16x8 b1 = *(LAS const bf16x8*)(Kr + RSWZ(32 + r32, cb));
        p0 = __builtin_amdgcn_mfma_f32_32x32x16_bf16(b0, qr[8 + d0], p0, 0, 0, 0); p1 = __builtin_amdgcn_mfma_f32_32x32x16_bf16(b1, qr[8 + d0], p1, 0, 0, 0); }
}
__device__ __forceinline__ int v_st(int k, int c) { const int kk = (k & ~0xC) | ((k & 4) << 1) | ((k & 8) >> 1); return ((kk >> 3) * 4 + (c >> 5)) * 512 + ((kk & 7) * 32 + (c & 31)) * 2; }
__device__ __forceinline__ int v_rd_base(int lane) { return ((lane & 3) << 3) | (((lane >> 2) & 3) << 6) | (((lane >> 4) & 1) << 5) | (((lane >> 5) & 1) << 8); }
constexpr int v_rd_off(int d0, int ks, int half) { return d0 * 512 + ks * 4096 + half * 2048; }
template <int OFF> __device__ __forceinline__ s16x4 tr_read(int vb) { s16x4 r; asm volatile("ds_read_b64_tr_b16 %0, %1 offset:%2" : "=&v"(r) : "v"(vb), "i"(OFF) : "memory"); return r; }
template <int D0> __device__ __forceinline__ void pv_one(f32x16& od, int vb, bf16x8 pa0, bf16x8 pa1, bf16x8 pa2, bf16x8 pa3) {
    const s16x4 l0 = tr_read<v_rd_off(D0, 0, 0)>(vb), h0 = tr_read<v_rd_off(D0, 0, 1)>(vb), l1 = tr_read<v_rd_off(D0, 1, 0)>(vb), h1 = tr_read<v_rd_off(D0, 1, 1)>(vb);
    const s16x4 l2 = tr_read<v_rd_off(D0, 2, 0)>(vb), h2 = tr_read<v_rd_off(D0, 2, 1)>(vb), l3 = tr_read<v_rd_off(D0, 3, 0)>(vb), h3 = tr_read<v_rd_off(D0, 3, 1)>(vb);
    asm volatile("s_waitcnt lgkmcnt(0)" ::: "memory"); SBAR();
#define PK(L, H) (bf16x8){L[0], L[1], L[2], L[3], H[0], H[1], H[2], H[3]}
    od = __builtin_amdgcn_mfma_f32_32x32x16_bf16(pa0, PK(l0, h0), od, 0, 0, 0);
    od = __builtin_amdgcn_mfma_f32_32x32x16_bf16(pa1, PK(l1, h1), od, 0, 0, 0);
    od = __builtin_amdgcn_mfma_f32_32x32x16_bf16(pa2, PK(l2, h2), od, 0, 0, 0);
    od = __builtin_amdgcn_mfma_f32_32x32x16_bf16(pa3, PK(l3, h3), od, 0, 0, 0);
#undef PK
}
__device__ __forceinline__ void pv_d0(f32x16* o, int vb, bf16x8 pa0, bf16x8 pa1, bf16x8 pa2, bf16x8 pa3) {
    pv_one<0>(o[0], vb, pa0, pa1, pa2, pa3); pv_one<1>(o[1], vb, pa0, pa1, pa2, pa3); pv_one<2>(o[2], vb, pa0, pa1, pa2, pa3); pv_one<3>(o[3], vb, pa0, pa1, pa2, pa3);
}

__device__ __forceinline__ void unit(int b, int h, int qb, const bf16_t* __restrict__ QCAT, const bf16_t* __restrict__ KCAT, const bf16_t* __restrict__ KRN, const bf16_t* __restrict__ Vb, const bf16_t* __restrict__ SGM, bf16_t* MIX, LAS unsigned char* lds, int wv) {
    int lane = lane_id(); asm volatile("" : "+v"(lane));
    const int wid = wv, tid = (wv << 6) | lane, r32 = lane & 31, hi = lane >> 5;
    const long rowbase = (long)b * SEQ; const int q0 = qb * 256;
    LAS unsigned char* V_lds = lds + L_V; LAS unsigned char* KN_lds = lds + L_KN; LAS unsigned char* KR_lds = lds + L_KR;
    LAS float* wsf = (LAS float*)(lds + L_WS) + wid * 64; LAS float* li_l = wsf; LAS float* al_l = wsf + 32;
    const bf16_t* Kh = KCAT + rowbase * LDK + h * DNOPE; const bf16_t* Vh = Vb + rowbase * LDV + h * DV; const bf16_t* Kr = KRN + rowbase * DROPE;
    float m_reg = -1e30f, l_reg = 0.f; f32x16 o[4]; o[0] = f32x16{}; o[1] = f32x16{}; o[2] = f32x16{}; o[3] = f32x16{};
    bf16x8 qr[12];
    { const bf16_t* Qw = QCAT + (rowbase + q0 + wid * QBLK + r32) * LDQ + h * DQK + hi * 8;
#pragma unroll
      for (int d0 = 0; d0 < 12; ++d0) qr[d0] = *(const bf16x8*)(Qw + d0 * 16); }
    const int cw = 4 * qb + (wid >> 1);
    const int NT = 4 * qb + 4;
    const int sr = tid >> 4, sc = (tid & 15) * 8, vst0 = v_st(sr, sc), vst1 = v_st(32 + sr, sc);
    const int krr = tid >> 3, krc = (tid & 7) * 8;
    const int vb0 = (int)(uintptr_t)V_lds + v_rd_base(lane);
    bf16x8 sv0, sv1, sk0, sk1, skr;
#define SLOAD(k0) do { sv0 = *(const bf16x8*)(Vh + (long)((k0) + sr) * LDV + sc); sv1 = *(const bf16x8*)(Vh + (long)((k0) + 32 + sr) * LDV + sc); \
    sk0 = *(const bf16x8*)(Kh + (long)((k0) + sr) * LDK + sc); sk1 = *(const bf16x8*)(Kh + (long)((k0) + 32 + sr) * LDK + sc); \
    skr = *(const bf16x8*)(Kr + (long)((k0) + krr) * DROPE + krc); } while (0)
#define SWRITE(bb) do { *(LAS bf16x8*)(V_lds + (bb) * SHM_V + vst0) = sv0; *(LAS bf16x8*)(V_lds + (bb) * SHM_V + vst1) = sv1; \
    *(LAS bf16x8*)(KN_lds + (bb) * SHM_KN + KSWZ(sr, sc * 2)) = sk0; *(LAS bf16x8*)(KN_lds + (bb) * SHM_KN + KSWZ(32 + sr, sc * 2)) = sk1; \
    *(LAS bf16x8*)(KR_lds + (bb) * SHM_KR + RSWZ(krr, krc * 2)) = skr; } while (0)
#define RESC(a) do { if (__any((a) < 1.f)) { if (hi == 0) al_l[r32] = (a); asm volatile("s_waitcnt lgkmcnt(0)" ::: "memory"); \
    _Pragma("unroll") for (int d = 0; d < 4; ++d) _Pragma("unroll") for (int r = 0; r < 16; ++r) o[d][r] *= al_l[crow(r, hi)]; } } while (0)
#define QKT(P0, P1, bb, j) do { if ((j) <= cw) qkt(P0, P1, KN_lds + (bb) * SHM_KN, KR_lds + (bb) * SHM_KR, qr, r32, hi); \
    else { _Pragma("unroll") for (int r = 0; r < 16; ++r) { P0[r] = -1e30f; P1[r] = -1e30f; } } } while (0)
#define PV(bb, j) do { if ((j) <= cw) pv_d0(o, vb0 + (bb) * SHM_V, pa0, pa1, pa2, pa3); } while (0)
    f32x16 pA0, pA1, pB0, pB1; float alA, alB; bf16x8 pa0, pa1, pa2, pa3;
    SLOAD(0); SWRITE(0); __syncthreads();
    QKT(pA0, pA1, 0, 0); partialSM(pA0, pA1, m_reg, alA);
    SLOAD(KVBLK); SWRITE(1); __syncthreads();
    for (int j = 1; j + 1 < NT; j += 2) {
        SBAR(); QKT(pB0, pB1, 1, j);
        finishSM(pA0, pA1, alA, l_reg, pa0, pa1, pa2, pa3); SBAR();
        SLOAD((j + 1) * KVBLK); SBAR();
        PV(0, j - 1); partialSM(pB0, pB1, m_reg, alB);
        __syncthreads(); SWRITE(0);
        RESC(alB); __syncthreads();
        SBAR(); QKT(pA0, pA1, 0, j + 1);
        finishSM(pB0, pB1, alB, l_reg, pa0, pa1, pa2, pa3); SBAR();
        SLOAD((j + 2) * KVBLK); SBAR();
        PV(1, j); partialSM(pA0, pA1, m_reg, alA);
        __syncthreads(); SWRITE(1);
        RESC(alA); __syncthreads();
    }
    SBAR(); QKT(pB0, pB1, 1, NT - 1);
    finishSM(pA0, pA1, alA, l_reg, pa0, pa1, pa2, pa3); SBAR();
    PV(0, NT - 2); partialSM(pB0, pB1, m_reg, alB);
    __syncthreads(); RESC(alB);
    finishSM(pB0, pB1, alB, l_reg, pa0, pa1, pa2, pa3); SBAR();
    PV(1, NT - 1);
    if (hi == 0) li_l[r32] = l_reg; asm volatile("s_waitcnt lgkmcnt(0)" ::: "memory");
    float rli[16];
#pragma unroll
    for (int r = 0; r < 16; ++r) rli[r] = __builtin_amdgcn_rcpf(li_l[crow(r, hi)]);
    __syncthreads();
    LAS bf16_t* stg = (LAS bf16_t*)(lds + wid * 8192);
#pragma unroll
    for (int r = 0; r < 16; ++r) { const int orow = crow(r, hi);
#pragma unroll
        for (int d0 = 0; d0 < 4; ++d0) { const float v = o[d0][r] * rli[r]; stg[orow * 128 + d0 * 32 + r32] = (bf16_t)(cvtpk(v, 0.f) & 0xffffu); } }
    asm volatile("s_waitcnt lgkmcnt(0)" ::: "memory");
    const long orow0 = rowbase + q0 + wid * QBLK;
#pragma unroll
    for (int i = 0; i < 8; ++i) { const int row = i * 4 + (lane >> 4), ch = lane & 15; const u32x4 v = *(LAS const u32x4*)(stg + row * 128 + ch * 8);
        const u32x4 gq = *(const u32x4*)(SGM + (orow0 + row) * 1024 + h * DV + ch * 8); u32x4 w;
        w.x = cvtpk(__uint_as_float(v.x << 16) * __uint_as_float(gq.x << 16), __uint_as_float(v.x & 0xffff0000u) * __uint_as_float(gq.x & 0xffff0000u));
        w.y = cvtpk(__uint_as_float(v.y << 16) * __uint_as_float(gq.y << 16), __uint_as_float(v.y & 0xffff0000u) * __uint_as_float(gq.y & 0xffff0000u));
        w.z = cvtpk(__uint_as_float(v.z << 16) * __uint_as_float(gq.z << 16), __uint_as_float(v.z & 0xffff0000u) * __uint_as_float(gq.z & 0xffff0000u));
        w.w = cvtpk(__uint_as_float(v.w << 16) * __uint_as_float(gq.w << 16), __uint_as_float(v.w & 0xffff0000u) * __uint_as_float(gq.w & 0xffff0000u));
        *(u32x4*)(MIX + (orow0 + row) * DM + DPOOL + h * DV + ch * 8) = w; }
    __syncthreads();
#undef SLOAD
#undef SWRITE
#undef RESC
#undef QKT
#undef PV
}
}

namespace sattn {
__device__ __forceinline__ int crow(int r, int hi) { return (r & 3) + 8 * (r >> 2) + 4 * hi; }
__device__ __forceinline__ bf16x8 packf8(const f32x16& a, int base, float s) {
    u32x4 w; w.x = cvtpk(a[base + 0] * s, a[base + 1] * s); w.y = cvtpk(a[base + 2] * s, a[base + 3] * s); w.z = cvtpk(a[base + 4] * s, a[base + 5] * s); w.w = cvtpk(a[base + 6] * s, a[base + 7] * s);
    return __builtin_bit_cast(bf16x8, w);
}
constexpr int NKB = (SKV_S + 31) / 32;
constexpr int WROW = 528;
constexpr int PS_OFF = 69632;
constexpr int QF_OFF = 256 * WROW;
constexpr int CQ_STRIDE = 260;

__device__ __forceinline__ void unit(int b, int h, const bf16_t* __restrict__ CKVB, const bf16_t* __restrict__ KRB, const bf16_t* __restrict__ CKVN, const bf16_t* __restrict__ KRN, const bf16_t* __restrict__ CT,
                                     const bf16_t* __restrict__ Wukv_t, const bf16_t* __restrict__ QCAT, const bf16_t* __restrict__ SGM, bf16_t* MIX, LAS unsigned char* lds, LAS unsigned char* scr, int wv) {
    int lane = lane_id(); asm volatile("" : "+v"(lane));
    const int wid = wv, tid = (wv << 6) | lane, r32 = lane & 31, hh = lane >> 5;
    LAS unsigned char* qf = lds + QF_OFF;
    { const bf16_t* Wsrc = Wukv_t + (size_t)h * 256 * KVRANK;
#pragma unroll 4
      for (int i = 0; i < 8; ++i) { const int gi = tid + 512 * i, row = gi >> 5, c16 = gi & 31; const u32x4 v = *(const u32x4*)(Wsrc + (size_t)gi * 8);
          *(LAS u32x4*)(lds + row * WROW + (c16 << 4)) = v; } }
    { const bf16_t* qp = QCAT + (size_t)(MP + b * DSEQ + (r32 & 15)) * (NHEAD * DQK) + h * DQK;
      for (int f = wid; f < 12; f += 8) { u32x4 v = {0u, 0u, 0u, 0u};
          if (r32 < DSEQ) { if (f < 8) { const bf16_t* p = qp + (f >> 1) * 32 + (f & 1) * 16 + 4 * hh; const u32x2 lo = *(const u32x2*)p, hi2 = *(const u32x2*)(p + 8); v = (u32x4){lo.x, lo.y, hi2.x, hi2.y}; }
                            else v = *(const u32x4*)(qp + DNOPE + (f - 8) * 16 + 8 * hh); }
          *(LAS u32x4*)(qf + f * 1024 + lane * 16) = v; } }
    __syncthreads();
    float m_run = -1e30f, l_run = 0.f; f32x4 ol[16];
#pragma unroll
    for (int i = 0; i < 16; ++i) ol[i] = (f32x4){0.f, 0.f, 0.f, 0.f};
    LAS float* rks = (LAS float*)(lds + MISC_OFF + 256) + wid * 32;
    LAS unsigned char* ps = lds + PS_OFF + wid * 2048;
    LAS const unsigned char* wk = lds + r32 * WROW + hh * 16; LAS const unsigned char* qfl = qf + lane * 16;
    const int q16 = lane & 15, kq = lane >> 4;
    const bf16_t* ctl = CT + (size_t)lane * 8; const bf16_t* cbl = CKVB + (size_t)lane * 8;
    for (int kb = wid; kb < NKB; kb += 8) {
        int key = kb * 32 + r32; if (key > SKV_S - 1) key = SKV_S - 1;
        const bf16_t* kp = (key < PAST ? KRB + (size_t)(b * PAST + key) * DROPE : KRN + (size_t)(MP + b * DSEQ + key - PAST) * DROPE) + 8 * hh;
        f32x16 z = f32x16{}; float ssq = 0.f;
        bf16x8 rf[4];
#pragma unroll
        for (int s = 0; s < 4; ++s) rf[s] = *(const bf16x8*)(kp + 16 * s);
        {
        bf16x8 cf[16];
#pragma unroll
        for (int s = 0; s < 16; ++s) cf[s] = *(const bf16x8*)(cbl + (size_t)(kb * 16 + s) * 512);
#pragma unroll
        for (int dh = 0; dh < 2; ++dh) {
            f32x16 acc[2];
#pragma unroll
            for (int d2 = 0; d2 < 2; ++d2) { acc[d2] = f32x16{};
#pragma unroll
                for (int s = 0; s < 16; ++s) { const bf16x8 wa = *(LAS const bf16x8*)(wk + (dh * 2 + d2) * 32 * WROW + s * 32);
                    acc[d2] = __builtin_amdgcn_mfma_f32_32x32x16_bf16(wa, cf[s], acc[d2], 0, 0, 0); } }
            SBAR();
            bf16x8 kn[4];
#pragma unroll
            for (int d2 = 0; d2 < 2; ++d2) {
#pragma unroll
                for (int r = 0; r < 16; ++r) ssq += acc[d2][r] * acc[d2][r];
                kn[2 * d2] = packf8(acc[d2], 0, 1.f); kn[2 * d2 + 1] = packf8(acc[d2], 8, 1.f); }
            SBAR();
#pragma unroll
            for (int f = 0; f < 4; ++f) { const bf16x8 qb = *(LAS const bf16x8*)(qfl + (dh * 4 + f) * 1024); z = __builtin_amdgcn_mfma_f32_32x32x16_bf16(kn[f], qb, z, 0, 0, 0); }
            SBAR();
        }
        }
        bf16x8 af[16];
        { const bf16_t* ck = ctl + (size_t)kb * 16 * 512;
#pragma unroll
          for (int lb = 0; lb < 16; ++lb) af[lb] = *(const bf16x8*)(ck + lb * 512); }
        { auto rr = __builtin_amdgcn_permlane32_swap(__float_as_uint(ssq), __float_as_uint(ssq), false, false); ssq = __uint_as_float(rr[0]) + __uint_as_float(rr[1]); }
        rks[lane & 31] = 1.0f / sqrtf(ssq * (1.f / DNOPE) + EPS);
        asm volatile("s_waitcnt lgkmcnt(0)" ::: "memory");
#pragma unroll
        for (int g4 = 0; g4 < 4; ++g4) { const f32x4 rv = *(LAS const f32x4*)(rks + 8 * g4 + 4 * hh);
#pragma unroll
            for (int j = 0; j < 4; ++j) z[4 * g4 + j] *= rv[j]; }
#pragma unroll
        for (int s = 0; s < 4; ++s) { const bf16x8 qb = *(LAS const bf16x8*)(qfl + (8 + s) * 1024); z = __builtin_amdgcn_mfma_f32_32x32x16_bf16(rf[s], qb, z, 0, 0, 0); }
        SBAR();
        if (kb == NKB - 1) {
#pragma unroll
            for (int r = 0; r < 16; ++r) if (kb * 32 + crow(r, hh) >= SKV_S) z[r] = -1e30f;
        }
        float mx = z[0];
#pragma unroll
        for (int r = 1; r < 16; ++r) mx = fmaxf(mx, z[r]);
        { auto rr = __builtin_amdgcn_permlane32_swap(__float_as_uint(mx), __float_as_uint(mx), false, false); mx = fmaxf(__uint_as_float(rr[0]), __uint_as_float(rr[1])); }
        const float mn = fmaxf(m_run, mx), alpha = __builtin_amdgcn_exp2f(m_run - mn); m_run = mn;
        float psum = 0.f;
#pragma unroll
        for (int r = 0; r < 16; ++r) { z[r] = __builtin_amdgcn_exp2f(z[r] - mn); psum += z[r]; }
        l_run = l_run * alpha + psum;
        if (r32 < DSEQ) {
#pragma unroll
            for (int k4 = 0; k4 < 4; ++k4) { u32x2 w; w.x = cvtpk(z[4 * k4], z[4 * k4 + 1]); w.y = cvtpk(z[4 * k4 + 2], z[4 * k4 + 3]); *(LAS u32x2*)(ps + (r32 * 4 + k4) * 16 + 8 * hh) = w; }
            if (hh == 0) *(LAS float*)(ps + 1024 + 4 * r32) = alpha;
        }
        asm volatile("s_waitcnt lgkmcnt(0)" ::: "memory");
        const bf16x8 pf = *(LAS const bf16x8*)(ps + (q16 * 4 + kq) * 16); const float al16 = *(LAS const float*)(ps + 1024 + 4 * q16);
        SBAR();
#pragma unroll
        for (int lb = 0; lb < 16; ++lb) ol[lb] = __builtin_amdgcn_mfma_f32_16x16x32_bf16(af[lb], pf, ol[lb] * al16, 0, 0, 0);
        SBAR();
    }
    { auto rr = __builtin_amdgcn_permlane32_swap(__float_as_uint(l_run), __float_as_uint(l_run), false, false); l_run = __uint_as_float(rr[0]) + __uint_as_float(rr[1]); }
    __syncthreads();
    LAS float* comb = (LAS float*)lds; LAS float* ml = (LAS float*)(lds + QF_OFF);
    const int lane2 = lane_id(), tid2 = (wv << 6) | lane2;
    { const int qq = lane2 & 15, rq = lane2 >> 4;
#pragma unroll
      for (int lb = 0; lb < 16; ++lb) *(LAS f32x4*)(comb + (wid * 16 + qq) * CQ_STRIDE + lb * 16 + 4 * rq) = ol[lb];
      if (lane2 < DSEQ) { ml[wid * 16 + lane2] = m_run; ml[128 + wid * 16 + lane2] = l_run; } }
    __syncthreads();
    { const int q = tid2 >> 5, l0 = (tid2 & 31) * 8; float M = ml[q];
#pragma unroll
      for (int w = 1; w < 8; ++w) M = fmaxf(M, ml[w * 16 + q]);
      float L = 0.f; f32x4 a0 = {0.f, 0.f, 0.f, 0.f}, a1 = {0.f, 0.f, 0.f, 0.f};
#pragma unroll
      for (int w = 0; w < 8; ++w) { const float e = __builtin_amdgcn_exp2f(ml[w * 16 + q] - M); L += ml[128 + w * 16 + q] * e; const LAS float* cp = comb + (w * 16 + q) * CQ_STRIDE + l0;
          a0 += *(LAS const f32x4*)cp * e; a1 += *(LAS const f32x4*)(cp + 4) * e; }
      const float rl = 1.0f / L;
      __syncthreads();
      *(LAS f32x4*)(comb + q * CQ_STRIDE + l0) = a0 * rl; *(LAS f32x4*)(comb + q * CQ_STRIDE + l0 + 4) = a1 * rl; }
    __syncthreads();
    { const int q16b = lane2 & 15, kqb = lane2 >> 4; const bf16_t* wvp = Wukv_t + ((size_t)h * 256 + 128 + wid * 16 + q16b) * KVRANK + 8 * kqb;
      const LAS float* arow = comb + q16b * CQ_STRIDE + 8 * kqb;
      f32x4 od = {0.f, 0.f, 0.f, 0.f};
#pragma unroll
      for (int ks = 0; ks < 8; ++ks) { const f32x4 x0 = *(LAS const f32x4*)(arow + 32 * ks), x1 = *(LAS const f32x4*)(arow + 32 * ks + 4);
          const bf16x8 af2 = __builtin_bit_cast(bf16x8, pack8(x0, x1)); const bf16x8 bf2 = *(const bf16x8*)(wvp + 32 * ks);
          od = __builtin_amdgcn_mfma_f32_16x16x32_bf16(af2, bf2, od, 0, 0, 0); }
      const int dim = wid * 16 + q16b;
#pragma unroll
      for (int r = 0; r < 4; ++r) { const size_t row = (size_t)(MP + b * DSEQ + 4 * kqb + r);
          const float gt = bf2f(SGM[row * 1024 + h * DV + dim]); MIX[row * DM + DPOOL + h * DV + dim] = (bf16_t)(cvtpk(od[r] * gt, 0.f) & 0xffffu); } }
    __syncthreads();
}
}

__device__ __forceinline__ void bf8_to_f(const u32x4 v, float (&d)[8]) {
    d[0] = __uint_as_float(v.x << 16); d[1] = __uint_as_float(v.x & 0xffff0000u); d[2] = __uint_as_float(v.y << 16); d[3] = __uint_as_float(v.y & 0xffff0000u);
    d[4] = __uint_as_float(v.z << 16); d[5] = __uint_as_float(v.z & 0xffff0000u); d[6] = __uint_as_float(v.w << 16); d[7] = __uint_as_float(v.w & 0xffff0000u); }
template <int W>
__device__ __forceinline__ void pool_window_run(int m0, int col, const bf16_t* __restrict__ Z, const bf16_t* __restrict__ SGP, const float* __restrict__ pscale, bf16_t* MIX) {
    const bool smp = m0 >= MP; const int sb = (m0 - MP) >> 4;
    const int u0 = smp ? POOLH + ((m0 - MP) & 15) : (m0 & (SEQ - 1));
    const long base_new = smp ? (long)(MP + sb * DSEQ) - POOLH : (long)(m0 - u0);
    const long base_hist = (long)MT + sb * POOLH;
    u32x4 zr[W + 7], gq[8];
#pragma unroll
    for (int i = 0; i < W + 7; ++i) { const int u = u0 - (W - 1) + i; zr[i] = (u32x4){0u, 0u, 0u, 0u};
        if (u >= 0) zr[i] = *(const u32x4*)(Z + ((smp && u < POOLH) ? base_hist + u : base_new + u) * DPOOL + col); }
#pragma unroll
    for (int r = 0; r < 8; ++r) gq[r] = *(const u32x4*)(SGP + (size_t)(m0 + r) * DPOOL + col);
    const f32x4 p0 = *(const f32x4*)(pscale + col), p1 = *(const f32x4*)(pscale + col + 4);
    float S[8];
#pragma unroll
    for (int i = 0; i < 8; ++i) S[i] = 0.f;
#pragma unroll
    for (int k = 0; k < W - 1; ++k) { float t[8]; bf8_to_f(zr[k], t);
#pragma unroll
        for (int i = 0; i < 8; ++i) S[i] += t[i]; }
#pragma unroll
    for (int r = 0; r < 8; ++r) { const int u = u0 + r; float zc[8], gv[8], td[8], ov[8]; bf8_to_f(zr[W - 1 + r], zc); bf8_to_f(gq[r], gv); bf8_to_f(zr[r], td);
#pragma unroll
        for (int i = 0; i < 8; ++i) S[i] += zc[i];
        const int pos1 = smp ? SEQ : u + 1; const float rc = 1.0f / (float)(pos1 < W ? pos1 : W);
#pragma unroll
        for (int i = 0; i < 8; ++i) ov[i] = (S[i] * rc - zc[i]) * (i < 4 ? p0[i] : p1[i - 4]) * gv[i];
        u32x4 wv4; wv4.x = cvtpk(ov[0], ov[1]); wv4.y = cvtpk(ov[2], ov[3]); wv4.z = cvtpk(ov[4], ov[5]); wv4.w = cvtpk(ov[6], ov[7]);
        *(u32x4*)(MIX + (size_t)(m0 + r) * DM + col) = wv4;
#pragma unroll
        for (int i = 0; i < 8; ++i) S[i] -= td[i]; }
}
__device__ __forceinline__ void pool_window_block(int blk, const bf16_t* __restrict__ Z, const bf16_t* __restrict__ SGP, const float* __restrict__ pscale, bf16_t* MIX, int wv) {
    const int lane = lane_id(), g = wv & 3, m0 = blk * 32 + ((lane >> 5) + 2 * (wv >> 2)) * 8, col = g * 256 + (lane & 31) * 8;
    if (g == 0) pool_window_run<2>(m0, col, Z, SGP, pscale, MIX);
    else if (g == 1) pool_window_run<4>(m0, col, Z, SGP, pscale, MIX);
    else if (g == 2) pool_window_run<8>(m0, col, Z, SGP, pscale, MIX);
    else pool_window_run<16>(m0, col, Z, SGP, pscale, MIX);
}

#define XB_TMO      128
#define XB_XCNT(j)  (256  + 64 * (j))
#define XB_XSUB(j)  (1280 + 64 * (j))
#define XB_XGEN(j)  (2304 + 64 * (j))
#define XB_TOP      3328
#define XB_TOPGEN   3392
#define XCD_BAR_WORDS 3456
#define XB_SPIN_CAP (1u << 22)
__device__ __forceinline__ unsigned xb_ld(unsigned* p)              { return __hip_atomic_load(p, __ATOMIC_RELAXED, __HIP_MEMORY_SCOPE_AGENT); }
__device__ __forceinline__ unsigned xb_add(unsigned* p, unsigned v) { return __hip_atomic_fetch_add(p, v, __ATOMIC_RELAXED, __HIP_MEMORY_SCOPE_AGENT); }
__device__ __forceinline__ unsigned xb_xcc_id() { return (unsigned)__builtin_amdgcn_s_getreg((3 << 11) | 20) & 0xFu; }
#define XB_SPIN(cond, bar) do { unsigned _sp = 0; while (cond) { __builtin_amdgcn_s_sleep(1); \
    if ((++_sp & 255u) == 0u) { if (xb_ld(&(bar)[XB_TMO])) break; if (_sp > XB_SPIN_CAP) { atomicAdd(&(bar)[XB_TMO], 1u); break; } } } } while (0)
struct XcdBarrier { unsigned* bar; unsigned x; volatile LAS unsigned* st; };
__device__ __forceinline__ XcdBarrier xcd_barrier_post(unsigned* bar, volatile LAS unsigned* st, int wv) {
    XcdBarrier b; b.bar = bar; b.x = xb_xcc_id(); b.st = st;
    if (TIDX(wv) == 0) (void)xb_add(&bar[XB_XCNT(b.x)], 1u);
    return b;
}
__device__ __forceinline__ void xcd_barrier_complete(unsigned* bar, unsigned x, unsigned& nloc, unsigned& nx) {
    const unsigned G = gridDim.x * gridDim.y * gridDim.z;
    unsigned sum, cnt, mine, sp = 0u;
    for (;;) {
        sum = 0u; cnt = 0u; mine = 0u;
#pragma unroll
        for (unsigned j = 0; j < 16; ++j) { const unsigned c = xb_ld(&bar[XB_XCNT(j)]); sum += c; cnt += (c > 0u) ? 1u : 0u; mine = (j == x) ? c : mine; }
        if (sum == G) break;
        __builtin_amdgcn_s_sleep(1);
        if ((++sp & 255u) == 0u) { if (xb_ld(&bar[XB_TMO])) break; if (sp > XB_SPIN_CAP) { atomicAdd(&bar[XB_TMO], 1u); break; } }
    }
    nloc = mine > 0u ? mine : 1u; nx = cnt > 0u ? cnt : 1u;
}
__device__ __forceinline__ void xcd_barrier(const XcdBarrier& b, int wv) {
    asm volatile("s_waitcnt vmcnt(0)" ::: "memory");
    __syncthreads();
    if (TIDX(wv) == 0) {
        unsigned* bar = b.bar;
        __builtin_amdgcn_s_waitcnt(0);
        unsigned nloc = b.st[0], nx = b.st[1];
        if (nloc == 0u) { xcd_barrier_complete(bar, b.x, nloc, nx); b.st[0] = nloc; b.st[1] = nx; }
        const unsigned old = xb_add(&bar[XB_XSUB(b.x)], 1u);
        const unsigned gen = old / nloc;
        if (old + 1u == (gen + 1u) * nloc) {
            __builtin_amdgcn_fence(__ATOMIC_RELEASE, "agent");
            asm volatile("s_waitcnt vmcnt(0)" ::: "memory");
            const unsigned og = xb_add(&bar[XB_TOP], 1u);
            const unsigned tg = og / nx;
            if (og + 1u == (tg + 1u) * nx) xb_add(&bar[XB_TOPGEN], 1u);
            else XB_SPIN(xb_ld(&bar[XB_TOPGEN]) == tg, bar);
            __builtin_amdgcn_fence(__ATOMIC_ACQUIRE, "agent");
            xb_add(&bar[XB_XGEN(b.x)], 1u);
            asm volatile("s_waitcnt vmcnt(0)" ::: "memory");
        } else {
            XB_SPIN(xb_ld(&bar[XB_XGEN(b.x)]) == gen, bar);
            __builtin_amdgcn_fence(__ATOMIC_ACQUIRE, "agent");
            asm volatile("s_waitcnt vmcnt(0)" ::: "memory");
        }
    }
    __syncthreads();
}

constexpr int N_PHASES = 5;
__global__ void __launch_bounds__(512, 2) hymba_fwd(Args a) {
    extern __shared__ __attribute__((aligned(16))) unsigned char lds_raw[];
    LAS unsigned char* lds = (LAS unsigned char*)lds_raw;
    LAS unsigned char* scr = lds + SCR_OFF;
    volatile LAS unsigned* MISC = (volatile LAS unsigned*)(lds + MISC_OFF);
    const int wv = __builtin_amdgcn_readfirstlane((int)threadIdx.x >> 6);
    const int tid = TIDX(wv);
    const int G = gridDim.x; const int bx = blockIdx.x; const int vcu = (G % 8 == 0) ? (bx % 8) * (G / 8) + bx / 8 : bx;
    unsigned char* ws = a.ws; float* out = a.out;
    if (tid < 64) MISC[tid] = 0u;
    __syncthreads();
    XcdBarrier bar; bar.bar = (unsigned*)(ws + WS_CTL) + 1024 + a.li * XCD_BAR_WORDS; bar.x = 0; bar.st = nullptr;
    const bool one_launch = (a.ph_hi - a.ph_lo) > 1;
    if (one_launch) bar = xcd_barrier_post((unsigned*)(ws + WS_CTL) + 1024 + a.li * XCD_BAR_WORDS, MISC + 8, wv);
    const int lo = a.ph_lo, hi = a.ph_hi;
#ifndef PHASE_MASK
#define PHASE_MASK 63
#endif
#define IN(k) (((PHASE_MASK >> (k)) & 1) && lo <= (k) && (k) < hi)
#define SEAM(k) do { if (IN(k) && IN((k) + 1)) xcd_barrier(bar, wv); } while (0)
#define WSP(T, off) ((T*)(ws + (off)))
    if (IN(0)) { p0_prologue(a, lds, vcu, G, wv, 0); __syncthreads(); }
    SEAM(0);
    if (IN(1)) {
        pg8::SchedP1 S{(const char*)ws, bx, G};
        pg8::EpiInProj E{ws, out};
        pg8::gemm_phase(lds, scr, S, E, wv);
        __syncthreads(); p0_prologue(a, lds, vcu, G, wv, 1);
    }
    SEAM(1);
    if (IN(2)) {
        { pg8::SchedP2 S{(const char*)ws, bx, G};
          pg8::EpiP2 E{ws};
          pg8::gemm_phase(lds, scr, S, E, wv); }
        {
            const float* c1 = AIN(I_CCKV);
            unsigned* cctr = (unsigned*)(ws + WS_CTL) + 11520 + 64 * a.li; constexpr int NC = (DBATCH - NBT_A) * 256 / 8;
            for (;;) {
                if (TIDX(wv) == 0) MISC[22] = __hip_atomic_fetch_add(cctr, 1u, __ATOMIC_RELAXED, __HIP_MEMORY_SCOPE_AGENT);
                __syncthreads();
                const int ch = (int)MISC[22];
                __syncthreads();
                if (ch >= NC) break;
                const int item = ch * 8 + wv, bb = NBT_A + (item >> 8), kbk = (item & 255) >> 3, nb = item & 7;
                cache_item(c1 + (size_t)bb * PAST * KVRANK, ckvb_base(out, bb), ckvt_base(out, bb), 64 * kbk, 32 * nb, (LAS float*)(lds + wv * 16384), lane_id(), true, true);
            }
            { const bf16_t* CKVN = WSP(bf16_t, WS_CKVN);
              for (int i = vcu * 512 + TIDX(wv); i < DBATCH * 16 * 64; i += G * 512) { const int bb = i >> 10, sb = (i >> 6) & 15, ln = i & 63;
                  const bf16_t* nk = CKVN + (size_t)(MP + bb * DSEQ) * KVRANK; const size_t fo = ((size_t)(64 * 16 + sb) * 64 + ln) * 8;
                  { const int t = ln & 31; u32x4 w = {0u, 0u, 0u, 0u}; if (t < DSEQ) w = *(const u32x4*)(nk + (size_t)t * KVRANK + 16 * sb + 8 * (ln >> 5));
                    *(u32x4*)(ckvb_base(out, bb) + fo) = w; }
                  { const int kq = ln >> 4; u32x4 w = {0u, 0u, 0u, 0u};
                    if (kq < 2) { const bf16_t* p = nk + (size_t)(8 * kq) * KVRANK + 16 * sb + (ln & 15);
                        w.x = p[0] | ((unsigned)p[KVRANK] << 16); w.y = p[2 * KVRANK] | ((unsigned)p[3 * KVRANK] << 16); w.z = p[4 * KVRANK] | ((unsigned)p[5 * KVRANK] << 16); w.w = p[6 * KVRANK] | ((unsigned)p[7 * KVRANK] << 16); }
                    *(u32x4*)(ckvt_base(out, bb) + fo) = w; } } }
        }
    }
    SEAM(2);
    if (IN(3)) {
        const int qx = bx & 7; unsigned* ctr = (unsigned*)(ws + WS_CTL) + 8192 + 1024 * a.li + 64 * qx;
        for (;;) {
            if (TIDX(wv) == 0) MISC[20] = __hip_atomic_fetch_add(ctr, 1u, __ATOMIC_RELAXED, __HIP_MEMORY_SCOPE_AGENT);
            __syncthreads();
            const int it = (int)MISC[20];
            __syncthreads();
            if (it >= 98) break;
            if (it >= 64) { const int blk = (it - 64) * 8 + qx; pool_window_block(blk, WSP(bf16_t, WS_Z), WSP(bf16_t, WS_SGP), AIN(I_PSCALE), WSP(bf16_t, WS_MIX), wv); }
            else if (it >= 8 && it < 40) { const int j = it - 8, sb = qx * 4 + (j >> 3), sh = j & 7;
                sattn::unit(sb, sh, ckvb_base(out, sb), WSP(bf16_t, WS_KRB), WSP(bf16_t, WS_CKVN), WSP(bf16_t, WS_KRN), ckvt_base(out, sb), WSP(bf16_t, WS_WUKV), WSP(bf16_t, WS_QCAT), WSP(bf16_t, WS_SGM), WSP(bf16_t, WS_MIX), lds, scr, wv); }
            else { const int k = it < 8 ? it : it - 32, qb = 7 - (k >> 2), bh = qx * 4 + (k & 3);
                pattn::unit(bh >> 3, bh & 7, qb, WSP(bf16_t, WS_QCAT), WSP(bf16_t, WS_KCAT), WSP(bf16_t, WS_KRN), WSP(bf16_t, WS_V), WSP(bf16_t, WS_SGM), WSP(bf16_t, WS_MIX), lds, wv); }
        }
    }
    SEAM(3);
    if (IN(4)) {
        unsigned* pcnt = (unsigned*)(ws + WS_CTL) + 13312 + 2560 * a.li;
        pg8::EpiP45 E{ws, out};
        { pg8::SchedP45 S{(const char*)ws, pcnt, bx, G, 1}; pg8::gemm_phase(lds, scr, S, E, wv); }
        { pg8::SchedP45 S{(const char*)ws, pcnt, bx, G, 2}; pg8::gemm_phase(lds, scr, S, E, wv); }
    }
#undef IN
#undef SEAM
}

extern "C" void kernel_launch(void* const* d_in, const int* in_sizes, int n_in, void* d_out, int out_size, void* d_ws, size_t ws_size, hipStream_t stream) {
    static int grid = 0;
    if (grid == 0) {
        if (n_in != 24 || in_sizes[0] != MP * DM || out_size != 21164032 || ws_size < WS_END) {
            fprintf(stderr, "kernel_launch: shape mismatch: n_in %d in0 %d out %d ws %zu (need >= %zu)\n", n_in, n_in > 0 ? in_sizes[0] : -1, out_size, ws_size, (size_t)WS_END); grid = -1; return; }
        int dev = 0, cus = 0, per_cu = 0;
        if (hipGetDevice(&dev) != hipSuccess || hipDeviceGetAttribute(&cus, hipDeviceAttributeMultiprocessorCount, dev) != hipSuccess) { fprintf(stderr, "kernel_launch: device query failed\n"); grid = -1; return; }
        if (hipFuncSetAttribute((const void*)hymba_fwd, hipFuncAttributeMaxDynamicSharedMemorySize, LDS_BYTES) != hipSuccess) { fprintf(stderr, "kernel_launch: hipFuncSetAttribute failed\n"); grid = -1; return; }
        if (hipOccupancyMaxActiveBlocksPerMultiprocessor(&per_cu, (const void*)hymba_fwd, 512, LDS_BYTES) != hipSuccess || per_cu < 1)
            fprintf(stderr, "kernel_launch: note: occupancy query reports %d workgroups per CU\n", per_cu);
        (void)hipGetLastError();
        grid = cus;
    }
    if (grid < 0) return;
    if (hipMemsetAsync((char*)d_ws + WS_CTL, 0, CTL_ZERO_BYTES, stream) != hipSuccess) { fprintf(stderr, "kernel_launch: memset failed\n"); return; }
    Args a{};
    for (int i = 0; i < 24; ++i) a.in[i] = (const float*)d_in[i];
    a.out = (float*)d_out; a.ws = (unsigned char*)d_ws;
#if MK_N_LAUNCHES == 1
    a.ph_lo = 0; a.ph_hi = N_PHASES;
    hipLaunchKernelGGL(hymba_fwd, dim3(grid), dim3(512), LDS_BYTES, stream, a);
#else
    for (int p = 0; p < N_PHASES; ++p) { a.ph_lo = p; a.ph_hi = p + 1; hipLaunchKernelGGL(hymba_fwd, dim3(grid), dim3(512), LDS_BYTES, stream, a); }
#endif
    const hipError_t le = hipPeekAtLastError();
    if (le != hipSuccess) fprintf(stderr, "kernel_launch: launch failed: %s\n", hipGetErrorName(le));
}
```

Measured before the change: 577.6 us.

## Split-K with distributed reduction, masked epilogues, backfill attention phase with chunk work

Turns phase-1 GEMM scheduling into split-K, where each slice reduces a quarter of the rows after a spin-wait ticket barrier, replacing the previous scheme in which only the last arriving slice ran the reduction. Epilogues are masked per slice, and the q-norm sum-of-squares now uses a cross-wave reduction so each row stores two partials instead of eight. Idle blocks in the attention phase are backfilled with leftover p1 chunk work. Smaller changes add nontemporal loads, hoist gate loads, and reorder cache loads. The spin wait risks stalls if slices are not co-resident, and the diff spans many loosely related edits.

```diff
diff --git a/kernel.hip b/kernel.hip
--- a/kernel.hip
+++ b/kernel.hip
@@ -52,7 +52,7 @@
 constexpr size_t WS_PBF = 45 * MiB;
 constexpr size_t WS_XN = 49 * MiB + MiB / 2;
 constexpr size_t WS_KRB = 227 * MiB;
-constexpr int CKVT_LD = 2080; constexpr size_t CKVT_B = (size_t)KVRANK * CKVT_LD * 2; constexpr int NBT_A = 20;
+constexpr int CKVT_LD = 2080; constexpr size_t CKVT_B = (size_t)KVRANK * CKVT_LD * 2; constexpr int NBT_A = 8;
 constexpr size_t OB_CKVB = 0, OB_CKVT = (size_t)DBATCH * CKVT_B;
 static_assert(2 * (size_t)DBATCH * CKVT_B <= (size_t)MT * DM * 4, "cache copies fit in the y region of d_out");
 constexpr int NB_EARLY = 0;
@@ -62,6 +62,7 @@
 constexpr size_t WS_SGP = 117 * MiB + MiB / 2;
 constexpr size_t WS_Z = 134 * MiB + MiB / 2;
 constexpr size_t WS_PV = WS_SGP;
+constexpr size_t WS_PVS = WS_XN;
 constexpr size_t WS_SGM = 152 * MiB + MiB / 2;
 constexpr size_t WS_QCAT = 169 * MiB + MiB / 2;
 constexpr size_t WS_KCAT = 195 * MiB;
@@ -164,7 +165,7 @@
 #pragma unroll
         for (int i = 0; i < 2; ++i) { nvA[i] = (unsigned)(RA[i] * nxt.lda + CC[i]); nvB[i] = (unsigned)(RB[i] * nxt.ldb + CC[i]); }
         const unsigned nhA = nxt.half ? 0u : (unsigned)(HALF * nxt.lda * 2), nhB = (unsigned)(HALF * nxt.ldb * 2);
-        const char* nA = nxt.A; const char* nB = nxt.B; nrot = ((S.c & 7) * nxt.nt) >> 3; const int nmask = nxt.nt - 1;
+        const char* nA = nxt.A; const char* nB = nxt.B; nrot = has_next ? (((S.c & 7) * nxt.nt) >> 3) : (rot + cur.nt - 2); const int nmask = nxt.nt - 1;
         int nt = __builtin_amdgcn_readfirstlane(cur.nt); asm volatile("" : "+s"(nt));
         const bool full = !cur.half;
         for (int t = 0; t < nt; t += 2) {
@@ -191,43 +192,40 @@
             PG8_WAIT_V(8); PG8_WAIT_L(0); PG8_BAR; if (full) { PG8_MMA(1, 0, At, B0); PG8_MMA(1, 1, At, B1); } PG8_BAR; PG8_SCHED;
         }
         if (wr == 0) PG8_BAR;
-        bool run_epi = true;
         if constexpr (Sched::SPLITK) {
             if (cur.slice >= 0) {
-                constexpr int NSLICE = 4; constexpr unsigned SLABB = HALF * BM * 4;
+                constexpr int NSLICE = Sched::NSLICE; constexpr unsigned SLABB = HALF * BM * 4;
                 float* sl = S.slab(cur); const rsrc_t rs = make_rsrc(sl, NSLICE * SLABB); const unsigned lo = (unsigned)(wid * 16 * 64 + lane) * 16u;
-#pragma unroll
-                for (int bj = 0; bj < 2; ++bj)
-#pragma unroll
-                    for (int m = 0; m < 4; ++m)
+                const int q = cur.slice;
+#pragma unroll
+                for (int m = 0; m < 4; ++m) if ((m * NSLICE) / 4 != q)
+#pragma unroll
+                    for (int bj = 0; bj < 2; ++bj)
 #pragma unroll
                         for (int n = 0; n < 2; ++n) st16_wt(rs, (unsigned)cur.slice * SLABB + lo + (unsigned)(bj * 8 + m * 2 + n) * 1024u, acc[0][bj][m][n]);
                 asm volatile("s_waitcnt vmcnt(0)" ::: "memory");
                 PG8_BAR; asm volatile("" ::: "memory");
-                volatile LAS unsigned* TK = (volatile LAS unsigned*)(lds + MISC_OFF) + 27;
-                if (wid == 0 && lane == 0) { const unsigned old = __hip_atomic_fetch_add(S.ticket(cur), 1u, __ATOMIC_RELAXED, __HIP_MEMORY_SCOPE_AGENT);
-                    if (old == NSLICE - 1) { __builtin_amdgcn_fence(__ATOMIC_ACQUIRE, "agent"); asm volatile("s_waitcnt vmcnt(0)" ::: "memory"); }
-                    *TK = old; }
-                asm volatile("s_waitcnt lgkmcnt(0)" ::: "memory"); PG8_BAR; asm volatile("" ::: "memory");
-                run_epi = (*TK == NSLICE - 1);
-                if (run_epi) {
-#pragma unroll
-                    for (int sp = 0; sp < NSLICE; ++sp) if (sp != cur.slice) { const char* ob = (const char*)sl + (size_t)sp * SLABB + lo;
+                if (wid == 0) {
+                    unsigned* tk = S.ticket(cur); unsigned sp = 0;
+                    if (lane == 0) __hip_atomic_fetch_add(tk, 1u, __ATOMIC_RELAXED, __HIP_MEMORY_SCOPE_AGENT);
+                    while ((unsigned)__builtin_amdgcn_readfirstlane(__hip_atomic_load(tk, __ATOMIC_RELAXED, __HIP_MEMORY_SCOPE_AGENT)) < (unsigned)NSLICE) { __builtin_amdgcn_s_sleep(2); if (++sp > (1u << 22)) break; }
+                    __builtin_amdgcn_fence(__ATOMIC_ACQUIRE, "agent");
+                    asm volatile("s_waitcnt vmcnt(0)" ::: "memory");
+                }
+                asm volatile("" ::: "memory"); PG8_BAR; asm volatile("" ::: "memory");
+#pragma unroll
+                for (int m = 0; m < 4; ++m) if ((m * NSLICE) / 4 == q) {
+#pragma unroll
+                    for (int sp = 0; sp < NSLICE; ++sp) if (sp != q) { const char* ob = (const char*)sl + (size_t)sp * SLABB + lo;
 #pragma unroll
                         for (int bj = 0; bj < 2; ++bj)
 #pragma unroll
-                            for (int m = 0; m < 4; ++m)
-#pragma unroll
-                                for (int n = 0; n < 2; ++n) acc[0][bj][m][n] += *(const f32x4*)(ob + (bj * 8 + m * 2 + n) * 1024); }
-                }
-                asm volatile("s_waitcnt lgkmcnt(0)" ::: "memory"); PG8_BAR; asm volatile("" ::: "memory");
+                            for (int n = 0; n < 2; ++n) acc[0][bj][m][n] += *(const f32x4*)(ob + (bj * 8 + m * 2 + n) * 1024); } }
             }
         }
-        if (run_epi) {
         { int fr_e = fr, fq_e = fq; asm volatile("" : "+v"(fr_e), "+v"(fq_e));
           E(acc, cur, wr, wc, fr_e, fq_e, scr); }
         S.done(cur, wid);
-        }
         if (!has_next) break;
         { int fr_e = fr, fq_e = fq; asm volatile("" : "+v"(fr_e), "+v"(fq_e)); E.init(acc, nxt, wr, wc, fr_e, fq_e); }
         cur = nxt; cA = nA; cB = nB; hA = nhA; hB = nhB; rot = nrot; ++ui;
@@ -314,12 +312,13 @@
         bf16_t* UBF = (bf16_t*)(ws + WS_UBF); bf16_t* SGP = (bf16_t*)(ws + WS_SGP); bf16_t* CQ = (bf16_t*)(ws + WS_CQ); bf16_t* CKVN = (bf16_t*)(ws + WS_CKVN); bf16_t* SGM = (bf16_t*)(ws + WS_SGM); bf16_t* KRN = (bf16_t*)(ws + WS_KRN);
         float* SSQCQ = (float*)(ws + WS_SSQCQ); const float* COS = (const float*)(ws + WS_COS); const float* SIN = (const float*)(ws + WS_SIN);
         const int row0 = u.row0 + wr * 64 + fr, cl = wc * 32 + 8 * fq, pn = u.pn;
+        const int mmask = u.slice >= 0 ? (3 << (2 * u.slice)) : 15;
         if (pn < 4) {
             const bool tail = (((u.row0 >> 8) & 7) == 7) || (u.row0 >= MP);
 #pragma unroll
             for (int ai = 0; ai < 2; ++ai) if (ai == 0 || !u.half)
 #pragma unroll
-                for (int m = 0; m < 4; ++m) { const int row = row0 + ai * HALF + m * 16; bf16_t* rp = UBF + (size_t)row * DPOOL + pn * BM + cl;
+                for (int m = 0; m < 4; ++m) { if (!((mmask >> m) & 1)) continue; const int row = row0 + ai * HALF + m * 16; bf16_t* rp = UBF + (size_t)row * DPOOL + pn * BM + cl;
 #pragma unroll
                     for (int bj = 0; bj < 2; ++bj) *(u32x4*)(rp + bj * HALF) = pack8(acc[ai][bj][m][0], acc[ai][bj][m][1]);
                     if (tail) { float* dst = nullptr;
@@ -333,21 +332,27 @@
 #pragma unroll
             for (int ai = 0; ai < 2; ++ai) if (ai == 0 || !u.half)
 #pragma unroll
-                for (int m = 0; m < 4; ++m) { bf16_t* rp = G0 + (size_t)(row0 + ai * HALF + m * 16) * 1024 + cl;
+                for (int m = 0; m < 4; ++m) { if (!((mmask >> m) & 1)) continue; bf16_t* rp = G0 + (size_t)(row0 + ai * HALF + m * 16) * 1024 + cl;
 #pragma unroll
                     for (int bj = 0; bj < 2; ++bj) { f32x4 a = acc[ai][bj][m][0], b = acc[ai][bj][m][1];
 #pragma unroll
                         for (int j = 0; j < 4; ++j) { a[j] = silu_f(a[j]); b[j] = silu_f(b[j]); }
                         *(u32x4*)(rp + bj * HALF) = pack8(a, b); } }
         } else if (pn < 10) {
-#pragma unroll
-            for (int ai = 0; ai < 2; ++ai) if (ai == 0 || !u.half)
-#pragma unroll
-                for (int m = 0; m < 4; ++m) { const int row = row0 + ai * HALF + m * 16; bf16_t* rp = CQ + (size_t)row * QRANK + (pn - 8) * BM + cl; float s = 0.f;
-#pragma unroll
-                    for (int bj = 0; bj < 2; ++bj) { *(u32x4*)(rp + bj * HALF) = pack8(acc[ai][bj][m][0], acc[ai][bj][m][1]); s += sq4(acc[ai][bj][m][0]) + sq4(acc[ai][bj][m][1]); }
-                    s = fq_sum(s);
-                    if (fq == 0) SSQCQ[(size_t)row * 8 + (pn - 8) * 4 + wc] = s; }
+            float p[1][2][4];
+#pragma unroll
+            for (int ai = 0; ai < 2; ++ai)
+#pragma unroll
+                for (int m = 0; m < 4; ++m) { p[0][ai][m] = 0.f; if (ai == 1 && u.half) continue; const int row = row0 + ai * HALF + m * 16; bf16_t* rp = CQ + (size_t)row * QRANK + (pn - 8) * BM + cl; float s = 0.f;
+#pragma unroll
+                    for (int bj = 0; bj < 2; ++bj) { if ((mmask >> m) & 1) *(u32x4*)(rp + bj * HALF) = pack8(acc[ai][bj][m][0], acc[ai][bj][m][1]); s += sq4(acc[ai][bj][m][0]) + sq4(acc[ai][bj][m][1]); }
+                    p[0][ai][m] = fq_sum(s); }
+            xwave_rowsum<1>(p, scr, wr, wc, fr, fq);
+            if (wc == 0 && fq == 0) {
+#pragma unroll
+                for (int ai = 0; ai < 2; ++ai) if (ai == 0 || !u.half)
+#pragma unroll
+                    for (int m = 0; m < 4; ++m) if ((mmask >> m) & 1) SSQCQ[(size_t)(row0 + ai * HALF + m * 16) * 2 + (pn - 8)] = p[0][ai][m]; }
         } else if (pn == 10) {
             float p[1][2][4];
 #pragma unroll
@@ -364,7 +369,7 @@
 #pragma unroll
             for (int ai = 0; ai < 2; ++ai) if (ai == 0 || !u.half)
 #pragma unroll
-                for (int m = 0; m < 4; ++m) { const int row = row0 + ai * HALF + m * 16; const float r = 1.0f / sqrtf(p[0][ai][m] * (1.f / KVRANK) + EPS);
+                for (int m = 0; m < 4; ++m) { if (!((mmask >> m) & 1)) continue; const int row = row0 + ai * HALF + m * 16; const float r = 1.0f / sqrtf(p[0][ai][m] * (1.f / KVRANK) + EPS);
                     float* dst = (row < MP ? out + O_CKVP + (size_t)row * KVRANK : out + O_CKVS + (size_t)(row - MP) * KVRANK) + cl; bf16_t* rp = CKVN + (size_t)row * KVRANK + cl;
 #pragma unroll
                     for (int bj = 0; bj < 2; ++bj) { const f32x4 a = acc[ai][bj][m][0] * r * gv[bj][0], b = acc[ai][bj][m][1] * r * gv[bj][1];
@@ -377,7 +382,7 @@
 #pragma unroll
                 for (int ai = 0; ai < 2; ++ai) if (ai == 0 || !u.half)
 #pragma unroll
-                    for (int m = 0; m < 4; ++m) { const int row = row0 + ai * HALF + m * 16; float s = 0.f;
+                    for (int m = 0; m < 4; ++m) { if (!((mmask >> m) & 1)) continue; const int row = row0 + ai * HALF + m * 16; float s = 0.f;
 #pragma unroll
                         for (int n = 0; n < 2; ++n) s += sq4(acc[ai][0][m][n]) + sq4(acc[ai][1][m][n]);
                         s = fq_sum(s); const float r = 1.0f / sqrtf(s * (1.f / DROPE) + EPS); const int pos = row_pos(row);
@@ -399,22 +404,24 @@
     __device__ __forceinline__ void operator()(Acc& acc, const Unit& u, int wr, int wc, int fr, int fq, LAS unsigned char* scr) const {
         bf16_t* QCAT = (bf16_t*)(ws + WS_QCAT); const float* SSQCQ = (const float*)(ws + WS_SSQCQ); const float* COS = (const float*)(ws + WS_COS); const float* SIN = (const float*)(ws + WS_SIN);
         const int row0 = u.row0 + wr * 64 + fr, pn = u.pn;
-        { f32x4 sa[2][4], sb[2][4];
+        { f32x2_t sq2[2][4];
 #pragma unroll
           for (int ai = 0; ai < 2; ++ai) if (ai == 0 || !u.half)
 #pragma unroll
-              for (int m = 0; m < 4; ++m) { const float* sp = SSQCQ + (size_t)(row0 + ai * HALF + m * 16) * 8; sa[ai][m] = *(const f32x4*)sp; sb[ai][m] = *(const f32x4*)(sp + 4); }
+              for (int m = 0; m < 4; ++m) sq2[ai][m] = *(const f32x2_t*)(SSQCQ + (size_t)(row0 + ai * HALF + m * 16) * 2);
 #pragma unroll
           for (int ai = 0; ai < 2; ++ai) if (ai == 0 || !u.half)
 #pragma unroll
-              for (int m = 0; m < 4; ++m) { const f32x4 a = sa[ai][m], b = sb[ai][m];
-                const float rq = 1.0f / sqrtf((((a[0] + a[1]) + (a[2] + a[3])) + ((b[0] + b[1]) + (b[2] + b[3]))) * (1.f / QRANK) + EPS);
+              for (int m = 0; m < 4; ++m) { const float rq = 1.0f / sqrtf((sq2[ai][m][0] + sq2[ai][m][1]) * (1.f / QRANK) + EPS);
 #pragma unroll
                 for (int bj = 0; bj < 2; ++bj)
 #pragma unroll
                     for (int n = 0; n < 2; ++n) acc[ai][bj][m][n] *= rq; }
           asm volatile("" ::: "memory"); }
         if (pn < 4) {
+            const int d0 = wc * 32 + 8 * fq; f32x4 gg[2];
+#pragma unroll
+            for (int n = 0; n < 2; ++n) gg[n] = *(const f32x4*)(gqn + d0 + 4 * n) * *(const f32x4*)(gkn + d0 + 4 * n) * C2;
             float p[2][2][4];
 #pragma unroll
             for (int bj = 0; bj < 2; ++bj)
@@ -423,9 +430,6 @@
 #pragma unroll
                     for (int m = 0; m < 4; ++m) p[bj][ai][m] = fq_sum(sq4(acc[ai][bj][m][0]) + sq4(acc[ai][bj][m][1]));
             xwave_rowsum<2>(p, scr, wr, wc, fr, fq);
-            const int d0 = wc * 32 + 8 * fq; f32x4 gg[2];
-#pragma unroll
-            for (int n = 0; n < 2; ++n) gg[n] = *(const f32x4*)(gqn + d0 + 4 * n) * *(const f32x4*)(gkn + d0 + 4 * n) * C2;
 #pragma unroll
             for (int ai = 0; ai < 2; ++ai) if (ai == 0 || !u.half)
 #pragma unroll
@@ -484,17 +488,18 @@
 #pragma unroll
             for (int m = 0; m < 4; ++m) { const int row = row0 + ai * HALF + m * 16; const float* xr = (row < MP ? xp + (size_t)row * DM : xs + (size_t)(row - MP) * DM) + col0;
 #pragma unroll
-                for (int bj = 0; bj < 2; ++bj) { if (ai == 0 || !u.half) { acc[ai][bj][m][0] = *(const f32x4*)(xr + bj * HALF); acc[ai][bj][m][1] = *(const f32x4*)(xr + bj * HALF + 4); }
+                for (int bj = 0; bj < 2; ++bj) { if (ai == 0 || !u.half) { acc[ai][bj][m][0] = __builtin_nontemporal_load((const f32x4*)(xr + bj * HALF)); acc[ai][bj][m][1] = __builtin_nontemporal_load((const f32x4*)(xr + bj * HALF + 4)); }
                                                  else { acc[ai][bj][m][0] = (f32x4){0.f, 0.f, 0.f, 0.f}; acc[ai][bj][m][1] = (f32x4){0.f, 0.f, 0.f, 0.f}; } } }
     }
     __device__ __forceinline__ void operator()(Acc& acc, const Unit& u, int wr, int wc, int fr, int fq, LAS unsigned char* scr) const {
         float* SSQH = (float*)(ws + WS_SSQH); const rsrc_t rH = make_rsrc(ws + WS_HBF, (unsigned)MT * DM * 2);
         const int row0 = u.row0 + wr * 64 + fr, col0 = u.pn * BM + wc * 32 + 8 * fq;
+        const int mmask = u.slice >= 0 ? (1 << u.slice) : 15;
         float p[1][2][4];
 #pragma unroll
         for (int ai = 0; ai < 2; ++ai) if (ai == 0 || !u.half)
 #pragma unroll
-            for (int m = 0; m < 4; ++m) { const int row = row0 + ai * HALF + m * 16; float s = 0.f;
+            for (int m = 0; m < 4; ++m) { const int row = row0 + ai * HALF + m * 16; float s = 0.f; p[0][ai][m] = 0.f; if (!((mmask >> m) & 1)) continue;
 #pragma unroll
                 for (int bj = 0; bj < 2; ++bj) { const f32x4 a = acc[ai][bj][m][0], b = acc[ai][bj][m][1];
                     const unsigned eo = (unsigned)(row * DM + col0 + bj * HALF);
@@ -505,7 +510,7 @@
 #pragma unroll
             for (int ai = 0; ai < 2; ++ai) if (ai == 0 || !u.half)
 #pragma unroll
-                for (int m = 0; m < 4; ++m) __hip_atomic_store(SSQH + (size_t)(row0 + ai * HALF + m * 16) * 8 + u.pn, p[0][ai][m], __ATOMIC_RELAXED, __HIP_MEMORY_SCOPE_AGENT);
+                for (int m = 0; m < 4; ++m) if ((mmask >> m) & 1) __hip_atomic_store(SSQH + (size_t)(row0 + ai * HALF + m * 16) * 8 + u.pn, p[0][ai][m], __ATOMIC_RELAXED, __HIP_MEMORY_SCOPE_AGENT);
         }
     }
 };
@@ -514,7 +519,7 @@
     EPI_INIT_ZERO
     float* Y; unsigned char* ws; const float* bias;
     __device__ __forceinline__ void operator()(Acc& acc, const Unit& u, int wr, int wc, int fr, int fq, LAS unsigned char*) const {
-        const bf16_t* PV = (const bf16_t*)(ws + WS_PV); const bf16_t* HB = (const bf16_t*)(ws + WS_HBF); const float* SSQH = (const float*)(ws + WS_SSQH);
+        const bf16_t* PV = u.row0 < MP ? (const bf16_t*)(ws + WS_PV) : (const bf16_t*)(ws + WS_PVS) - (size_t)MP * DM; const bf16_t* HB = (const bf16_t*)(ws + WS_HBF); const float* SSQH = (const float*)(ws + WS_SSQH);
         const int row0 = u.row0 + wr * 64 + fr, col0 = u.pn * BM + wc * 32 + 8 * fq;
         f32x4 bv[2][2];
 #pragma unroll
@@ -522,7 +527,8 @@
 #pragma unroll
         for (int ai = 0; ai < 2; ++ai) if (ai == 0 || !u.half)
 #pragma unroll
-            for (int m = 0; m < 4; ++m) { const int row = row0 + ai * HALF + m * 16; const f32x4 sa = *(const f32x4*)(SSQH + (size_t)row * 8), sb = *(const f32x4*)(SSQH + (size_t)row * 8 + 4);
+            for (int m = 0; m < 4; ++m) { if (u.slice >= 0 && m != u.slice) continue;
+                const int row = row0 + ai * HALF + m * 16; const f32x4 sa = *(const f32x4*)(SSQH + (size_t)row * 8), sb = *(const f32x4*)(SSQH + (size_t)row * 8 + 4);
                 const float rh = 1.0f / sqrtf((((sa[0] + sa[1]) + (sa[2] + sa[3])) + ((sb[0] + sb[1]) + (sb[2] + sb[3]))) * (1.f / DM) + EPS);
 #pragma unroll
                 for (int bj = 0; bj < 2; ++bj) { float* yp = Y + (size_t)row * DM + col0 + bj * HALF; const u32x4 pw = *(const u32x4*)(PV + (size_t)row * DM + col0 + bj * HALF);
@@ -539,20 +545,21 @@
 };
 
 struct SchedP1 { const char* ws; int c, G;
-    static constexpr bool SPLITK = false;
-    __device__ __forceinline__ float* slab(const Unit&) const { return nullptr; }
-    __device__ __forceinline__ unsigned* ticket(const Unit&) const { return nullptr; }
+    static constexpr bool SPLITK = true; static constexpr int NSLICE = 2;
+    __device__ __forceinline__ float* slab(const Unit& u) const { return (float*)(ws + WS_QCAT) + (size_t)u.uid * (NSLICE * HALF * BM); }
+    __device__ __forceinline__ unsigned* ticket(const Unit& u) const { return (unsigned*)(ws + WS_CTL) + 20480 + 64 * u.uid; }
     __device__ __forceinline__ void a_ready(const Unit&, int) const {}
     __device__ __forceinline__ void done(const Unit&, int) const {}
     __device__ __forceinline__ bool get(int i, Unit& u) const {
-        constexpr int NF = 32 * 16, NH = 4 * 16; int nf = (NF - c + G - 1) / G; nf = nf < 0 ? 0 : nf;
-        u.lda = DM; u.ldb = DM; u.nt = DM / BK; u.type = 0; u.slice = -1; u.uid = 0;
-        if (i < nf) { int pm, pn; grid_map(c + i * G, 32, 16, pm, pn); u.row0 = pm * BM; u.pn = pn; u.half = 0; }
-        else { const int t = c + (i - nf) * G; if (t >= NH) return false; u.row0 = MP + (t >> 4) * HALF; u.pn = t & 15; u.half = 1; }
-        u.A = ws + WS_XN + (size_t)u.row0 * DM * 2; u.B = ws + WS_WIN + (size_t)u.pn * BM * DM * 2; return true; }
+        constexpr int NF = 32 * 16, NS = 4 * 16 * NSLICE; int nf = (NF - c + G - 1) / G; nf = nf < 0 ? 0 : nf;
+        int row0, pn, half = 0, slice = -1, uid = 0, nt = DM / BK; size_t koff = 0; bool ok = true;
+        if (i < nf) { int pm; grid_map(c + i * G, 32, 16, pm, pn); row0 = pm * BM; }
+        else { const int j = c + (i - nf) * G; ok = j < NS; uid = (j >> 1) & 63; slice = j & 1; row0 = MP + (uid >> 4) * HALF; pn = uid & 15; half = 1; nt = DM / BK / NSLICE; koff = (size_t)slice * nt * BK * 2; }
+        u.lda = DM; u.ldb = DM; u.nt = nt; u.type = 0; u.slice = slice; u.uid = uid; u.row0 = row0; u.pn = pn; u.half = half;
+        u.A = ws + WS_XN + (size_t)row0 * DM * 2 + koff; u.B = ws + WS_WIN + (size_t)pn * BM * DM * 2 + koff; return ok; }
 };
 struct SchedP2 { const char* ws; int c, G;
-    static constexpr bool SPLITK = false;
+    static constexpr bool SPLITK = false; static constexpr int NSLICE = 1;
     __device__ __forceinline__ float* slab(const Unit&) const { return nullptr; }
     __device__ __forceinline__ unsigned* ticket(const Unit&) const { return nullptr; }
     __device__ __forceinline__ void a_ready(const Unit&, int) const {}
@@ -567,6 +574,9 @@
         L -= 256;
         if (L < 144) { grid_map(L, 36, 4, pm, pn); u.type = 2; u.lda = DPOOL; u.ldb = 256; u.nt = 4; u.row0 = pm * BM; u.pn = pn;
             u.A = ws + WS_UBF + ((size_t)u.row0 * DPOOL + pn * 256) * 2; u.B = ws + WS_WPOOL + (size_t)pn * BM * 256 * 2; return true; }
+        L -= 144;
+        if (L < 16) { u.type = 3; u.lda = DPLE; u.ldb = DPLE; u.nt = DPLE / BK; u.row0 = MP + (L >> 3) * BM; u.pn = L & 7;
+            u.A = ws + WS_PBF + (size_t)u.row0 * DPLE * 2; u.B = ws + WS_WPLE + (size_t)u.pn * BM * DPLE * 2; return true; }
         return false; }
 };
 struct EpiP2 { unsigned char* ws;
@@ -574,23 +584,23 @@
     __device__ __forceinline__ void operator()(Acc& acc, const Unit& u, int wr, int wc, int fr, int fq, LAS unsigned char* scr) const {
         if (u.type == 0) { const EpiQ q{ws, arg_in(13), arg_in(15), arg_in(14)}; q(acc, u, wr, wc, fr, fq, scr); }
         else if (u.type == 1) { const EpiKV kv{ws}; kv(acc, u, wr, wc, fr, fq, scr); }
-        else { const EpiBf16 z{(bf16_t*)(ws + WS_Z), DPOOL, 0}; z(acc, u, wr, wc, fr, fq, scr); } }
+        else if (u.type == 2) { const EpiBf16 z{(bf16_t*)(ws + WS_Z), DPOOL, 0}; z(acc, u, wr, wc, fr, fq, scr); }
+        else { const EpiBf16 e{(bf16_t*)(ws + WS_PVS) - (size_t)MP * DM, DM, 0}; e(acc, u, wr, wc, fr, fq, scr); } }
 };
 
 struct SchedP45 { const char* ws; unsigned* cnt; int c, G, stream;
-    static constexpr bool SPLITK = true;
+    static constexpr bool SPLITK = true; static constexpr int NSLICE = 4;
     __device__ __forceinline__ bool warm(const Unit&) const { return false; }
     __device__ __forceinline__ int panel_of(const Unit& u) const { return u.row0 < MP ? (u.row0 >> 8) : 32 + ((u.row0 - MP) >> 7); }
     __device__ __forceinline__ float* slab(const Unit& u) const { return (float*)(ws + (u.type == 0 ? WS_SGM : WS_V)) + (size_t)u.uid * (4 * HALF * BM); }
     __device__ __forceinline__ unsigned* ticket(const Unit& u) const { return cnt + 64 * ((u.type == 0 ? 38 : 70) + u.uid); }
     __device__ __forceinline__ bool get(int i, Unit& u) const {
-        constexpr int NF = 32 * 8, NS = 32 * 4, NH = 32; int pm = 0, pn = 0, type, row0, half = 0, slice = -1, uid = 0; bool ok = true;
-        int nf = (NF - c + G - 1) / G; nf = nf < 0 ? 0 : nf; int ns = (NS - c + G - 1) / G; ns = ns < 0 ? 0 : ns;
-        const int c2 = (c + G - (128 % G)) % G; int ns2 = (NS - c2 + G - 1) / G; ns2 = ns2 < 0 ? 0 : ns2;
+        constexpr int NF = 32 * 8, NS = 32 * 4; int pm = 0, pn = 0, type, row0, half = 0, slice = -1, uid = 0; bool ok = true;
+        int nf = (NF - c + G - 1) / G; nf = nf < 0 ? 0 : nf;
+        const int c2 = (c + G - (128 % G)) % G;
         if (stream == 1) {
-            if (i < 2 * nf) { grid_map(c + (i >> 1) * G, 32, 8, pm, pn); type = (i & 1) ? 1 : 0; row0 = pm * BM; }
-            else if (i - 2 * nf < ns) { const int j = c + (i - 2 * nf) * G; type = 0; uid = j >> 2; slice = j & 3; row0 = MP + (uid >> 3) * HALF; pn = uid & 7; half = 1; }
-            else { const int t = c2 + (i - 2 * nf - ns) * G; ok = t < NH; type = 1; row0 = MP + ((t >> 3) & 3) * HALF; pn = t & 7; half = 1; }
+            if (i < 2 * nf) { grid_map(c + (i >> 1) * G, 32, 8, pm, pn); type = ((i & 1) != (c < NS ? 1 : 0)) ? 1 : 0; row0 = pm * BM; }
+            else { const int j = c + (i - 2 * nf) * G; ok = j < NS; type = 0; uid = (j >> 2) & 31; slice = j & 3; row0 = MP + (uid >> 3) * HALF; pn = uid & 7; half = 1; }
         } else {
             type = 2;
             if (i < nf) { grid_map(c + i * G, 32, 8, pm, pn); row0 = pm * BM; }
@@ -604,19 +614,18 @@
     __device__ __forceinline__ void a_ready(const Unit& u, int wid) const {
         if (u.type != 2) return;
         if (wid == 0) {
-            unsigned* p1 = cnt + 64 * panel_of(u); unsigned* p2 = cnt + 64 * 37; const unsigned need2 = u.half ? 32u : 0u; unsigned sp = 0;
-            while ((unsigned)__builtin_amdgcn_readfirstlane(__hip_atomic_load(p1, __ATOMIC_RELAXED, __HIP_MEMORY_SCOPE_AGENT)) < 8u ||
-                   (unsigned)__builtin_amdgcn_readfirstlane(__hip_atomic_load(p2, __ATOMIC_RELAXED, __HIP_MEMORY_SCOPE_AGENT)) < need2) { __builtin_amdgcn_s_sleep(2); if (++sp > (1u << 24)) break; }
+            unsigned* p1 = cnt + 64 * panel_of(u); unsigned sp = 0;
+            while ((unsigned)__builtin_amdgcn_readfirstlane(__hip_atomic_load(p1, __ATOMIC_RELAXED, __HIP_MEMORY_SCOPE_AGENT)) < (u.half ? 32u : 8u)) { __builtin_amdgcn_s_sleep(2); if (++sp > (1u << 24)) break; }
             __builtin_amdgcn_fence(__ATOMIC_ACQUIRE, "agent");
             asm volatile("s_waitcnt vmcnt(0)" ::: "memory");
         }
         asm volatile("" ::: "memory"); __builtin_amdgcn_s_barrier(); asm volatile("" ::: "memory");
     }
     __device__ __forceinline__ void done(const Unit& u, int wid) const {
-        if (u.type == 2 || (u.type == 1 && !u.half)) return;
+        if (u.type != 0) return;
         asm volatile("s_waitcnt vmcnt(0)" ::: "memory");
         __builtin_amdgcn_s_barrier(); asm volatile("" ::: "memory");
-        if (wid == 0 && lane_id() == 0) __hip_atomic_fetch_add(cnt + 64 * (u.type == 1 ? 37 : panel_of(u)), 1u, __ATOMIC_RELAXED, __HIP_MEMORY_SCOPE_AGENT);
+        if (wid == 0 && lane_id() == 0) __hip_atomic_fetch_add(cnt + 64 * panel_of(u), 1u, __ATOMIC_RELAXED, __HIP_MEMORY_SCOPE_AGENT);
     }
 };
 struct EpiP45 { unsigned char* ws; float* out;
@@ -624,7 +633,7 @@
         if (u.type == 0 && u.slice <= 0) { const EpiOut o{arg_in(0), arg_in(1), out + O_Y, ws}; o.init(acc, u, wr, wc, fr, fq); } else acc_zero(acc); }
     __device__ __forceinline__ void operator()(Acc& acc, const Unit& u, int wr, int wc, int fr, int fq, LAS unsigned char* scr) const {
         if (u.type == 0) { const EpiOut o{nullptr, nullptr, out + O_Y, ws}; o(acc, u, wr, wc, fr, fq, scr); }
-        else if (u.type == 1) { const EpiBf16 e{(bf16_t*)(ws + WS_PV), DM, u.half}; e(acc, u, wr, wc, fr, fq, scr); }
+        else if (u.type == 1) { const EpiBf16 e{(bf16_t*)(ws + WS_PV), DM, 0}; e(acc, u, wr, wc, fr, fq, scr); }
         else { const EpiGate g{out + O_Y, ws, arg_in(22)}; g(acc, u, wr, wc, fr, fq, scr); } }
 };
 }
@@ -636,7 +645,7 @@
 __device__ __forceinline__ void cache_item(const float* W, bf16_t* CB, bf16_t* CT, int k0, int n0, LAS float* scr, int lane, bool doB, bool doT) {
     float tv[32];
 #pragma unroll
-    for (int i = 0; i < 32; ++i) tv[i] = W[(size_t)(k0 + 2 * i + (lane >> 5)) * KVRANK + n0 + (lane & 31)];
+    for (int i = 0; i < 32; ++i) tv[i] = __builtin_nontemporal_load(W + (size_t)(k0 + 2 * i + (lane >> 5)) * KVRANK + n0 + (lane & 31));
 #pragma unroll
     for (int i = 0; i < 32; ++i) scr[(2 * i + (lane >> 5)) * 33 + (lane & 31)] = tv[i];
     LDS_WAIT(); asm volatile("" ::: "memory");
@@ -654,10 +663,11 @@
 __device__ __forceinline__ bf16_t* ckvb_base(float* out, int b) { return (bf16_t*)((unsigned char*)out + OB_CKVB + (size_t)b * CKVT_B); }
 __device__ __forceinline__ bf16_t* ckvt_base(float* out, int b) { return (bf16_t*)((unsigned char*)out + OB_CKVT + (size_t)b * CKVT_B); }
 
-__device__ __forceinline__ void transpose_item(const float* W, int N, bf16_t* WT, int ldt, int k0, int n0, int drow0, const float* kgain, LAS float* scr, int lane) {
-    float tv[32];
-#pragma unroll
-    for (int i = 0; i < 32; ++i) tv[i] = W[(size_t)(k0 + 2 * i + (lane >> 5)) * N + n0 + (lane & 31)];
+__device__ __forceinline__ void transpose_load(float (&tv)[32], const float* W, int N, int k0, int n0, int lane) {
+#pragma unroll
+    for (int i = 0; i < 32; ++i) tv[i] = __builtin_nontemporal_load(W + (size_t)(k0 + 2 * i + (lane >> 5)) * N + n0 + (lane & 31));
+}
+__device__ __forceinline__ void transpose_finish(float (&tv)[32], bf16_t* WT, int ldt, int k0, int n0, int drow0, const float* kgain, LAS float* scr, int lane) {
     if (kgain) {
 #pragma unroll
         for (int i = 0; i < 32; ++i) tv[i] *= kgain[k0 + 2 * i + (lane >> 5)]; }
@@ -671,7 +681,11 @@
         *(u32x4*)(WT + (size_t)(drow0 + n) * ldt + k0 + 8 * c) = o; }
     LDS_WAIT(); asm volatile("" ::: "memory");
 }
-
+__device__ __forceinline__ void transpose_item(const float* W, int N, bf16_t* WT, int ldt, int k0, int n0, int drow0, const float* kgain, LAS float* scr, int lane) {
+    float tv[32]; transpose_load(tv, W, N, k0, n0, lane); transpose_finish(tv, WT, ldt, k0, n0, drow0, kgain, scr, lane);
+}
+
+__device__ __forceinline__ void p1_chunk(const struct Args& a, unsigned char* ws, int ch, LAS float* scr, int lane, int wave, int tid);
 __device__ __forceinline__ void p0_prologue(const Args& a, LAS unsigned char* lds, int vcu, int G, int wv, int part) {
     const int lane = lane_id(), wave = wv, tid = (wv << 6) | lane;
     LAS float* scr = (LAS float*)(lds + wave * 16384);
@@ -682,20 +696,38 @@
     if (part == 0) {
         constexpr int I_IN = 32 * 122;
         { const float* W = AIN(I_WIN);
-          for (int r = gw; r < I_IN; r += NGW) { const int kb = r / 122, nb = r % 122, n0 = 32 * nb; const int d = n0 < 2816 ? n0 : (n0 == 2816 ? 3840 : (n0 == 2848 ? 3968 : n0 - 64));
-              transpose_item(W, DIN, Win_t, DM, 64 * kb, n0, d, nullptr, scr, lane); } }
+          for (int r = gw; r < I_IN; r += 2 * NGW) {
+              const int r1 = r + NGW; const bool has1 = r1 < I_IN; float tvA[32], tvB[32];
+              const int kbA = r / 122, nA = 32 * (r % 122), dA = nA < 2816 ? nA : (nA == 2816 ? 3840 : (nA == 2848 ? 3968 : nA - 64));
+              const int kbB = r1 / 122, nB = 32 * (r1 % 122), dB = nB < 2816 ? nB : (nB == 2816 ? 3840 : (nB == 2848 ? 3968 : nB - 64));
+              transpose_load(tvA, W, DIN, 64 * kbA, nA, lane);
+              if (has1) transpose_load(tvB, W, DIN, 64 * kbB, nB, lane);
+              transpose_finish(tvA, Win_t, DM, 64 * kbA, nA, dA, nullptr, scr, lane);
+              if (has1) transpose_finish(tvB, Win_t, DM, 64 * kbB, nB, dB, nullptr, scr, lane); } }
         {
             bf16_t* XN = (bf16_t*)(ws + WS_XN); const float* gp = AIN(I_NORMG); const float* xp = AIN(I_XP); const float* xs = AIN(I_XS);
-            for (int m = gw; m < MT; m += NGW) {
-                const float* xr = (m < MP ? xp + (size_t)m * DM : xs + (size_t)(m - MP) * DM) + 4 * lane;
-                f32x4 v[8]; float sm = 0.f;
-#pragma unroll
-                for (int j = 0; j < 8; ++j) { v[j] = *(const f32x4*)(xr + 256 * j); sm += pg8::sq4(v[j]); }
+            f32x4 gv[8];
+#pragma unroll
+            for (int j = 0; j < 8; ++j) gv[j] = *(const f32x4*)(gp + 4 * lane + 256 * j);
+#define XN_LOAD(mm) do { const float* xr_ = ((mm) < MP ? xp + (size_t)(mm) * DM : xs + (size_t)((mm) - MP) * DM) + 4 * lane; _Pragma("unroll") for (int j = 0; j < 8; ++j) v[j] = __builtin_nontemporal_load((const f32x4*)(xr_ + 256 * j)); } while (0)
+            f32x4 v[8]; int m = gw;
+            if (m < MT) XN_LOAD(m);
+            while (m < MT) {
+                float sm = 0.f;
+#pragma unroll
+                for (int j = 0; j < 8; ++j) sm += pg8::sq4(v[j]);
                 const float r = 1.0f / sqrtf(wave_sum(sm) * (1.f / DM) + EPS);
-#pragma unroll
-                for (int j = 0; j < 8; ++j) { const f32x4 gv = *(const f32x4*)(gp + 4 * lane + 256 * j); const f32x4 o = v[j] * r * gv;
-                    u32x2 w; w.x = cvtpk(o[0], o[1]); w.y = cvtpk(o[2], o[3]); *(u32x2*)(XN + (size_t)m * DM + 4 * lane + 256 * j) = w; }
+                u32x2 w[8];
+#pragma unroll
+                for (int j = 0; j < 8; ++j) { const f32x4 o = v[j] * r * gv[j]; w[j].x = cvtpk(o[0], o[1]); w[j].y = cvtpk(o[2], o[3]); }
+                const int mn = m + NGW;
+                if (mn < MT) XN_LOAD(mn);
+                asm volatile("" ::: "memory");
+#pragma unroll
+                for (int j = 0; j < 8; ++j) *(u32x2*)(XN + (size_t)m * DM + 4 * lane + 256 * j) = w[j];
+                m = mn;
             }
+#undef XN_LOAD
         }
         {
             float* COS = (float*)(ws + WS_COS); float* SIN = (float*)(ws + WS_SIN);
@@ -708,36 +740,42 @@
         }
         return;
     }
+    unsigned* cctr = (unsigned*)(ws + WS_CTL) + 11776 + 64 * a.li;
+    volatile LAS unsigned* MISCp = (volatile LAS unsigned*)(lds + MISC_OFF);
+    if (tid == 0) MISCp[23] = __hip_atomic_fetch_add(cctr, 1u, __ATOMIC_RELAXED, __HIP_MEMORY_SCOPE_AGENT);
+    __syncthreads();
+    for (int ch = (int)MISCp[23];; ) {
+        __syncthreads();
+        if (ch >= 852 + NBT_A * 32 - 512) break;
+        unsigned nxt_ticket = 0u; if (tid == 0) nxt_ticket = __hip_atomic_fetch_add(cctr, 1u, __ATOMIC_RELAXED, __HIP_MEMORY_SCOPE_AGENT);
+        p1_chunk(a, ws, ch < 96 ? ch : ch + 512, scr, lane, wave, tid);
+        if (tid == 0) MISCp[23] = nxt_ticket;
+        __syncthreads();
+        ch = (int)MISCp[23];
+    }
+}
+__device__ __forceinline__ void p1_chunk(const Args& a, unsigned char* ws, int ch, LAS float* scr, int lane, int wave, int tid) {
     bf16_t* Wuq_t = (bf16_t*)(ws + WS_WUQ); bf16_t* Wukv_t = (bf16_t*)(ws + WS_WUKV); bf16_t* Wpool_t = (bf16_t*)(ws + WS_WPOOL);
     bf16_t* Wout_t = (bf16_t*)(ws + WS_WOUT); bf16_t* Wgate_t = (bf16_t*)(ws + WS_WGATE); bf16_t* Wple_t = (bf16_t*)(ws + WS_WPLE);
-    constexpr int I_UQ = 8 * 48, I_UKV = 4 * 64, I_POOL = 4 * 4 * 8, I_OUT = 32 * 64, I_GATE = 32 * 64, I_PLE = 4 * 64;
-    constexpr int NITEMS = I_UQ + I_UKV + I_POOL + I_OUT + I_GATE + I_PLE;
-    static_assert(NITEMS == 5120, "chunk map");
-    unsigned* cctr = (unsigned*)(ws + WS_CTL) + 11776 + 64 * a.li;
-    volatile LAS unsigned* MISCp = (volatile LAS unsigned*)(lds + MISC_OFF);
-    for (;;) {
-        if (tid == 0) MISCp[23] = __hip_atomic_fetch_add(cctr, 1u, __ATOMIC_RELAXED, __HIP_MEMORY_SCOPE_AGENT);
-        __syncthreads();
-        const int ch = (int)MISCp[23];
-        __syncthreads();
-        if (ch >= 852 + NBT_A * 32) break;
+    constexpr int I_UQ = 8 * 48, I_UKV = 4 * 64, I_POOL = 4 * 4 * 8, I_OUT = 32 * 64, I_GATE = 32 * 64;
+    {
         if (ch >= 852) { const int item = (ch - 852) * 8 + wave, bb = item >> 8, kbk = (item & 255) >> 3, nb = item & 7;
-            cache_item(AIN(I_CCKV) + (size_t)bb * PAST * KVRANK, ckvb_base(a.out, bb), ckvt_base(a.out, bb), 64 * kbk, 32 * nb, scr, lane, true, true); continue; }
+            cache_item(AIN(I_CCKV) + (size_t)bb * PAST * KVRANK, ckvb_base(a.out, bb), ckvt_base(a.out, bb), 64 * kbk, 32 * nb, scr, lane, true, true); return; }
         if (ch < 640) {
             int r = ch * 8 + wave;
             if (r < I_UQ) { const int kb = r / 48, nb = r % 48, n0 = 32 * nb, h = n0 / DQK, j0 = n0 % DQK;
                 const int d = j0 < 128 ? h * 128 + j0 : 1024 + 256 * (h >> 2) + 32 * (h & 3) + (j0 == 160 ? 128 : 0);
-                transpose_item(AIN(I_WUQ), NHEAD * DQK, Wuq_t, QRANK, 64 * kb, n0, d, AIN(I_QNG), scr, lane); continue; } r -= I_UQ;
-            if (r < I_UKV) { const int kb = r / 64, nb = r % 64; transpose_item(AIN(I_WUKV), 2048, Wukv_t, KVRANK, 64 * kb, 32 * nb, 32 * nb, nullptr, scr, lane); continue; } r -= I_UKV;
-            if (r < I_POOL) { const int gq = r / 32, kb = (r % 32) / 8, nb = r % 8; transpose_item(AIN(I_WPOOL) + (size_t)gq * 65536, 256, Wpool_t, 256, 64 * kb, 32 * nb, gq * 256 + 32 * nb, nullptr, scr, lane); continue; } r -= I_POOL;
-            if (r < I_OUT) { const int kb = r / 64, nb = r % 64; transpose_item(AIN(I_WOUT), DM, Wout_t, DM, 64 * kb, 32 * nb, 32 * nb, nullptr, scr, lane); continue; } r -= I_OUT;
-            if (r < I_GATE) { const int kb = r / 64, nb = r % 64; transpose_item(AIN(I_WGATE), DM, Wgate_t, DM, 64 * kb, 32 * nb, 32 * nb, AIN(I_PLENG), scr, lane); continue; } r -= I_GATE;
+                transpose_item(AIN(I_WUQ), NHEAD * DQK, Wuq_t, QRANK, 64 * kb, n0, d, AIN(I_QNG), scr, lane); return; } r -= I_UQ;
+            if (r < I_UKV) { const int kb = r / 64, nb = r % 64; transpose_item(AIN(I_WUKV), 2048, Wukv_t, KVRANK, 64 * kb, 32 * nb, 32 * nb, nullptr, scr, lane); return; } r -= I_UKV;
+            if (r < I_POOL) { const int gq = r / 32, kb = (r % 32) / 8, nb = r % 8; transpose_item(AIN(I_WPOOL) + (size_t)gq * 65536, 256, Wpool_t, 256, 64 * kb, 32 * nb, gq * 256 + 32 * nb, nullptr, scr, lane); return; } r -= I_POOL;
+            if (r < I_OUT) { const int kb = r / 64, nb = r % 64; transpose_item(AIN(I_WOUT), DM, Wout_t, DM, 64 * kb, 32 * nb, 32 * nb, nullptr, scr, lane); return; } r -= I_OUT;
+            if (r < I_GATE) { const int kb = r / 64, nb = r % 64; transpose_item(AIN(I_WGATE), DM, Wgate_t, DM, 64 * kb, 32 * nb, 32 * nb, AIN(I_PLENG), scr, lane); return; } r -= I_GATE;
             { const int kb = r / 64, nb = r % 64; transpose_item(AIN(I_WPLE), DM, Wple_t, DPLE, 64 * kb, 32 * nb, 32 * nb, nullptr, scr, lane); }
         } else if (ch < 708) {
             bf16_t* PBF = (bf16_t*)(ws + WS_PBF); const float* pp = AIN(I_PP); const float* ps = AIN(I_PS);
 #pragma unroll
             for (int k = 0; k < 8; ++k) { const int i = (ch - 640) * 4096 + tid + k * 512, m = i >> 5, c = (i & 31) * 8; const float* src = (m < MP ? pp + (size_t)m * DPLE : ps + (size_t)(m - MP) * DPLE) + c;
-                *(u32x4*)(PBF + (size_t)m * DPLE + c) = pack8(*(const f32x4*)src, *(const f32x4*)(src + 4)); }
+                *(u32x4*)(PBF + (size_t)m * DPLE + c) = pack8(__builtin_nontemporal_load((const f32x4*)src), __builtin_nontemporal_load((const f32x4*)(src + 4))); }
         } else if (ch < 724) {
             bf16_t* UBF = (bf16_t*)(ws + WS_UBF); const float* sp = AIN(I_SPOOL);
 #pragma unroll
@@ -747,7 +785,7 @@
         } else {
             const float* src = AIN(I_CKR) + (size_t)(ch - 724) * 32768; bf16_t* dst = (bf16_t*)(ws + WS_KRB) + (size_t)(ch - 724) * 32768;
 #pragma unroll
-            for (int k = 0; k < 8; ++k) { const int o = tid * 8 + k * 4096; *(u32x4*)(dst + o) = pack8(*(const f32x4*)(src + o), *(const f32x4*)(src + o + 4)); }
+            for (int k = 0; k < 8; ++k) { const int o = tid * 8 + k * 4096; *(u32x4*)(dst + o) = pack8(__builtin_nontemporal_load((const f32x4*)(src + o)), __builtin_nontemporal_load((const f32x4*)(src + o + 4))); }
         }
     }
 }
@@ -879,6 +917,10 @@
     __syncthreads(); RESC(alB);
     finishSM(pB0, pB1, alB, l_reg, pa0, pa1, pa2, pa3); SBAR();
     PV(1, NT - 1);
+    const long orow0 = rowbase + q0 + wid * QBLK;
+    u32x4 gqv[8];
+#pragma unroll
+    for (int i = 0; i < 8; ++i) gqv[i] = *(const u32x4*)(SGM + (orow0 + i * 4 + (lane >> 4)) * 1024 + h * DV + (lane & 15) * 8);
     if (hi == 0) li_l[r32] = l_reg; asm volatile("s_waitcnt lgkmcnt(0)" ::: "memory");
     float rli[16];
 #pragma unroll
@@ -890,10 +932,9 @@
 #pragma unroll
         for (int d0 = 0; d0 < 4; ++d0) { const float v = o[d0][r] * rli[r]; stg[orow * 128 + d0 * 32 + r32] = (bf16_t)(cvtpk(v, 0.f) & 0xffffu); } }
     asm volatile("s_waitcnt lgkmcnt(0)" ::: "memory");
-    const long orow0 = rowbase + q0 + wid * QBLK;
 #pragma unroll
     for (int i = 0; i < 8; ++i) { const int row = i * 4 + (lane >> 4), ch = lane & 15; const u32x4 v = *(LAS const u32x4*)(stg + row * 128 + ch * 8);
-        const u32x4 gq = *(const u32x4*)(SGM + (orow0 + row) * 1024 + h * DV + ch * 8); u32x4 w;
+        const u32x4 gq = gqv[i]; u32x4 w;
         w.x = cvtpk(__uint_as_float(v.x << 16) * __uint_as_float(gq.x << 16), __uint_as_float(v.x & 0xffff0000u) * __uint_as_float(gq.x & 0xffff0000u));
         w.y = cvtpk(__uint_as_float(v.y << 16) * __uint_as_float(gq.y << 16), __uint_as_float(v.y & 0xffff0000u) * __uint_as_float(gq.y & 0xffff0000u));
         w.z = cvtpk(__uint_as_float(v.z << 16) * __uint_as_float(gq.z << 16), __uint_as_float(v.z & 0xffff0000u) * __uint_as_float(gq.z & 0xffff0000u));
@@ -926,9 +967,11 @@
     const int wid = wv, tid = (wv << 6) | lane, r32 = lane & 31, hh = lane >> 5;
     LAS unsigned char* qf = lds + QF_OFF;
     { const bf16_t* Wsrc = Wukv_t + (size_t)h * 256 * KVRANK;
-#pragma unroll 4
-      for (int i = 0; i < 8; ++i) { const int gi = tid + 512 * i, row = gi >> 5, c16 = gi & 31; const u32x4 v = *(const u32x4*)(Wsrc + (size_t)gi * 8);
-          *(LAS u32x4*)(lds + row * WROW + (c16 << 4)) = v; } }
+      u32x4 wv8[8];
+#pragma unroll
+      for (int i = 0; i < 8; ++i) wv8[i] = *(const u32x4*)(Wsrc + (size_t)(tid + 512 * i) * 8);
+#pragma unroll
+      for (int i = 0; i < 8; ++i) { const int gi = tid + 512 * i, row = gi >> 5, c16 = gi & 31; *(LAS u32x4*)(lds + row * WROW + (c16 << 4)) = wv8[i]; } }
     { const bf16_t* qp = QCAT + (size_t)(MP + b * DSEQ + (r32 & 15)) * (NHEAD * DQK) + h * DQK;
       for (int f = wid; f < 12; f += 8) { u32x4 v = {0u, 0u, 0u, 0u};
           if (r32 < DSEQ) { if (f < 8) { const bf16_t* p = qp + (f >> 1) * 32 + (f & 1) * 16 + 4 * hh; const u32x2 lo = *(const u32x2*)p, hi2 = *(const u32x2*)(p + 8); v = (u32x4){lo.x, lo.y, hi2.x, hi2.y}; }
@@ -948,12 +991,12 @@
         const bf16_t* kp = (key < PAST ? KRB + (size_t)(b * PAST + key) * DROPE : KRN + (size_t)(MP + b * DSEQ + key - PAST) * DROPE) + 8 * hh;
         f32x16 z = f32x16{}; float ssq = 0.f;
         bf16x8 rf[4];
-#pragma unroll
-        for (int s = 0; s < 4; ++s) rf[s] = *(const bf16x8*)(kp + 16 * s);
         {
         bf16x8 cf[16];
 #pragma unroll
         for (int s = 0; s < 16; ++s) cf[s] = *(const bf16x8*)(cbl + (size_t)(kb * 16 + s) * 512);
+#pragma unroll
+        for (int s = 0; s < 4; ++s) rf[s] = *(const bf16x8*)(kp + 16 * s);
 #pragma unroll
         for (int dh = 0; dh < 2; ++dh) {
             f32x16 acc[2];
@@ -1226,6 +1269,21 @@
             else { const int k = it < 8 ? it : it - 32, qb = 7 - (k >> 2), bh = qx * 4 + (k & 3);
                 pattn::unit(bh >> 3, bh & 7, qb, WSP(bf16_t, WS_QCAT), WSP(bf16_t, WS_KCAT), WSP(bf16_t, WS_KRN), WSP(bf16_t, WS_V), WSP(bf16_t, WS_SGM), WSP(bf16_t, WS_MIX), lds, wv); }
         }
+        {
+            unsigned* wctr = (unsigned*)(ws + WS_CTL) + 12032 + 64 * a.li;
+            __syncthreads();
+            if (TIDX(wv) == 0) MISC[21] = __hip_atomic_fetch_add(wctr, 1u, __ATOMIC_RELAXED, __HIP_MEMORY_SCOPE_AGENT);
+            __syncthreads();
+            for (int ch = (int)MISC[21];; ) {
+                __syncthreads();
+                if (ch >= 512) break;
+                unsigned nxt_ticket = 0u; if (TIDX(wv) == 0) nxt_ticket = __hip_atomic_fetch_add(wctr, 1u, __ATOMIC_RELAXED, __HIP_MEMORY_SCOPE_AGENT);
+                p1_chunk(a, ws, 96 + ch, (LAS float*)(lds + wv * 16384), lane_id(), wv, TIDX(wv));
+                if (TIDX(wv) == 0) MISC[21] = nxt_ticket;
+                __syncthreads();
+                ch = (int)MISC[21];
+            }
+        }
     }
     SEAM(3);
     if (IN(4)) {
```

After: 530.4 us, median of 2. 8.2% less time.
